# Kernel tuning notes

Hardware: AMD Instinct MI355X
Metric: run time of the kernel (lower is better)

## Reference

```python
"""Hybrid diffusion / flow-matching backbone: DEPTH layers of one trunk with two parallel head groups per layer.

Group A is a chunked spatial-gating token MLP (gMLP style); group B is a bidirectional chunked gated linear attention (GLA). Both read the same adaLN-modulated, RMS-normalised input, and their outputs are concatenated into one output projection. The channel mixer is a dense SwiGLU FFN. Sandwich RMSNorm (pre and post) surrounds every sub-layer, and an adaLN gate scales each residual update. Context tokens form an un-noised prefix that runs through the same weights, modulated by c_ctx.

Inputs:
  x      (BATCH, SEQ, D_MODEL)      latent tokens, raster order over a GRID_W-wide grid
  c      (BATCH, D_MODEL)           per-sample conditioning vector
  ctx    (BATCH, CTX_LEN, D_MODEL)  context token sequence
  c_ctx  (D_MODEL,)                 learned conditioning vector for context tokens
  per-layer weights stacked along a leading DEPTH axis
Output: (BATCH, SEQ, D_MODEL) latent stream.
"""
import jax, jax.numpy as jnp
from jax import lax

D_MODEL = 2048
BATCH = 4
SEQ = 4096
DEPTH = 4

GRID_W = 64
CTX_LEN = 256
CHUNK = 128
ROWS_PER_CHUNK = CHUNK // GRID_W
MIX_W = D_MODEL
A_WIDTH = MIX_W // 2
A_HEADS = 8
A_HEAD_DIM = A_WIDTH // A_HEADS
B_WIDTH = MIX_W - A_WIDTH
B_HEADS = 4
B_DV = B_WIDTH // B_HEADS
B_DK = B_DV // 2
B_KEY_W = B_HEADS * B_DK
GATE_RANK = 16
GATE_TAU = 16.0
FFN_HIDDEN = -(-8 * D_MODEL // (3 * 256)) * 256
P_IN = 2 * A_WIDTH + 2 * B_KEY_W + 2 * B_WIDTH + 2 * GATE_RANK
EPS = 1e-6


def rms_norm(x, g):
    xf = x.astype(jnp.float32)
    y = xf * lax.rsqrt(jnp.mean(xf * xf, axis=-1, keepdims=True) + EPS)
    return (y * g.astype(jnp.float32)).astype(x.dtype)


def layer_norm(x, g, b):
    xf = x.astype(jnp.float32)
    mu = jnp.mean(xf, axis=-1, keepdims=True)
    var = jnp.mean(jnp.square(xf - mu), axis=-1, keepdims=True)
    y = (xf - mu) * lax.rsqrt(var + EPS)
    return (y * g.astype(jnp.float32) + b.astype(jnp.float32)).astype(x.dtype)


def modulate(h, shift, scale):
    return h * (1 + scale) + shift


def split_proj(p):
    sizes = (A_WIDTH, A_WIDTH, B_KEY_W, B_KEY_W, B_WIDTH, B_WIDTH, GATE_RANK, GATE_RANK)
    out, start = [], 0
    for s in sizes:
        out.append(p[..., start:start + s])
        start += s
    return out


def spatial_gating(u, v, ln_g, ln_b, w_s, b_s, n_chunks):
    bsz, length, _ = u.shape
    u = jax.nn.gelu(u).reshape(bsz, n_chunks, CHUNK, A_HEADS, A_HEAD_DIM)
    v = jax.nn.gelu(v).reshape(bsz, length, A_HEADS, A_HEAD_DIM)
    v = layer_norm(v, ln_g.reshape(A_HEADS, A_HEAD_DIM), ln_b.reshape(A_HEADS, A_HEAD_DIM))
    v = v.reshape(bsz, n_chunks, CHUNK, A_HEADS, A_HEAD_DIM)
    mixed = jnp.einsum('hij,bnjhd->bnihd', w_s, v) + b_s.T[None, None, :, :, None]
    return (u * mixed).reshape(bsz, length, A_WIDTH)


def gla_prep(q, k, v, d_f, d_b, wd2_f, bd_f, wd2_b, bd_b):
    bsz, length, _ = q.shape
    def heads(t, d):
        return t.astype(jnp.float32).reshape(bsz, length, B_HEADS, d)
    q = heads(q, B_DK) * (B_DK ** -0.5)
    k = heads(k, B_DK)
    v = heads(v, B_DV)
    la_f = heads(jax.nn.log_sigmoid((d_f @ wd2_f + bd_f).astype(jnp.float32)) / GATE_TAU, B_DK)
    la_b = heads(jax.nn.log_sigmoid((d_b @ wd2_b + bd_b).astype(jnp.float32)) / GATE_TAU, B_DK)
    return q, k, v, la_f, la_b


def gla_scan(q, k, v, log_a, s0):
    bsz, length, nh, _ = q.shape
    n = length // CHUNK
    def to_chunks(t):
        return t.reshape(bsz, n, CHUNK, nh, t.shape[-1]).transpose(1, 0, 3, 2, 4)
    tri = jnp.tril(jnp.ones((CHUNK, CHUNK), dtype=bool))[None, None, :, :, None]
    def step(s, inp):
        qc, kc, vc, gc = inp
        b = jnp.cumsum(gc, axis=2)
        b_last = b[:, :, -1:, :]
        rel = jnp.where(tri, b[:, :, :, None, :] - b[:, :, None, :, :], -jnp.inf)
        scores = jnp.einsum('bhid,bhjd,bhijd->bhij', qc, kc, jnp.exp(rel))
        o = jnp.einsum('bhij,bhje->bhie', scores, vc) + jnp.einsum('bhid,bhde->bhie', qc * jnp.exp(b), s)
        s = jnp.exp(b_last[:, :, 0, :, None]) * s + jnp.einsum('bhjd,bhje->bhde', kc * jnp.exp(b_last - b), vc)
        return s, o
    s_fin, o = lax.scan(step, s0, (to_chunks(q), to_chunks(k), to_chunks(v), to_chunks(log_a)))
    o = o.transpose(1, 0, 3, 2, 4).reshape(bsz, length, nh, -1)
    return o, s_fin


def bidir_gla(px, pc):
    qx, kx, vx, fx, bx = px
    qc, kc, vc, fc, bc = pc
    s0 = jnp.zeros((qx.shape[0], B_HEADS, B_DK, B_DV), jnp.float32)
    flip = lambda t: jnp.flip(t, axis=1)
    oc_f, sc_f = gla_scan(qc, kc, vc, fc, s0)
    ox_f, _ = gla_scan(qx, kx, vx, fx, sc_f)
    oc_b, sc_b = gla_scan(flip(qc), flip(kc), flip(vc), flip(bc), s0)
    ox_b, _ = gla_scan(flip(qx), flip(kx), flip(vx), flip(bx), sc_b)
    return ox_f + flip(ox_b), oc_f + flip(oc_b)


def gla_out(o, g, out_g):
    bsz, length = o.shape[:2]
    y = o * lax.rsqrt(jnp.mean(o * o, axis=-1, keepdims=True) + EPS) * out_g.astype(jnp.float32).reshape(B_HEADS, B_DV)
    return y.reshape(bsz, length, B_WIDTH).astype(g.dtype) * jax.nn.silu(g)


def swiglu(h, w_in, w_out):
    a, b = jnp.split(h @ w_in, 2, axis=-1)
    return (jax.nn.silu(a) * b) @ w_out


def trunk_layer(x, xc, c_act, cc_act, w_mod, b_mod, g_pre_mix, g_post_mix, g_pre_ffn, g_post_ffn, w_in, ln_g, ln_b, w_s, b_s, wd2_f, bd_f, wd2_b, bd_b, out_g, w_out, w_ffn_in, w_ffn_out, rows, update_ctx):
    mod_x = jnp.split((c_act @ w_mod + b_mod)[:, None, :], 6, axis=-1)
    mod_c = jnp.split(cc_act @ w_mod + b_mod, 6, axis=-1)
    hx = modulate(rms_norm(x, g_pre_mix), mod_x[0], mod_x[1])
    hc = modulate(rms_norm(xc, g_pre_mix), mod_c[0], mod_c[1])
    ux, vx, qx, kx, vvx, gx, dfx, dbx = split_proj(hx @ w_in)
    uc, vc, qc, kc, vvc, gc, dfc, dbc = split_proj(hc @ w_in)
    gla_x, gla_c = bidir_gla(gla_prep(qx, kx, vvx, dfx, dbx, wd2_f, bd_f, wd2_b, bd_b),
                             gla_prep(qc, kc, vvc, dfc, dbc, wd2_f, bd_f, wd2_b, bd_b))
    a_x = spatial_gating(ux, vx, ln_g, ln_b, w_s, b_s, rows // ROWS_PER_CHUNK)
    y_x = jnp.concatenate([a_x, gla_out(gla_x, gx, out_g)], axis=-1) @ w_out
    x = x + mod_x[2] * rms_norm(y_x, g_post_mix)
    f_x = swiglu(modulate(rms_norm(x, g_pre_ffn), mod_x[3], mod_x[4]), w_ffn_in, w_ffn_out)
    x = x + mod_x[5] * rms_norm(f_x, g_post_ffn)
    if update_ctx:
        a_c = spatial_gating(uc, vc, ln_g, ln_b, w_s, b_s, xc.shape[1] // CHUNK)
        y_c = jnp.concatenate([a_c, gla_out(gla_c, gc, out_g)], axis=-1) @ w_out
        xc = xc + mod_c[2] * rms_norm(y_c, g_post_mix)
        f_c = swiglu(modulate(rms_norm(xc, g_pre_ffn), mod_c[3], mod_c[4]), w_ffn_in, w_ffn_out)
        xc = xc + mod_c[5] * rms_norm(f_c, g_post_ffn)
    return x, xc


def setup_inputs(seed: int = 0) -> dict:
    key = jax.random.key(seed)
    ks = iter(jax.random.split(key, 32))
    f32 = jnp.float32
    def nrm(shape, scale=1.0):
        return jax.random.normal(next(ks), shape, f32) * scale
    def gain(shape):
        return 1.0 + nrm(shape, 0.05)
    L = DEPTH
    return {
        'x': nrm((BATCH, SEQ, D_MODEL)),
        'c': nrm((BATCH, D_MODEL)),
        'ctx': nrm((BATCH, CTX_LEN, D_MODEL)),
        'c_ctx': nrm((D_MODEL,)),
        'w_mod': nrm((L, D_MODEL, 6 * D_MODEL), 0.5 * D_MODEL ** -0.5),
        'b_mod': nrm((L, 6 * D_MODEL), 0.01),
        'g_pre_mix': gain((L, D_MODEL)),
        'g_post_mix': gain((L, D_MODEL)),
        'g_pre_ffn': gain((L, D_MODEL)),
        'g_post_ffn': gain((L, D_MODEL)),
        'w_in': nrm((L, D_MODEL, P_IN), D_MODEL ** -0.5),
        'gmlp_ln_g': gain((L, A_WIDTH)),
        'gmlp_ln_b': nrm((L, A_WIDTH), 0.01),
        'gmlp_ws': nrm((L, A_HEADS, CHUNK, CHUNK), CHUNK ** -0.5),
        'gmlp_bs': gain((L, A_HEADS, CHUNK)),
        'gla_wd2_fwd': nrm((L, GATE_RANK, B_KEY_W), GATE_RANK ** -0.5),
        'gla_bd_fwd': nrm((L, B_KEY_W), 0.1),
        'gla_wd2_bwd': nrm((L, GATE_RANK, B_KEY_W), GATE_RANK ** -0.5),
        'gla_bd_bwd': nrm((L, B_KEY_W), 0.1),
        'gla_out_g': gain((L, B_WIDTH)),
        'w_out': nrm((L, MIX_W, D_MODEL), MIX_W ** -0.5),
        'w_ffn_in': nrm((L, D_MODEL, 2 * FFN_HIDDEN), D_MODEL ** -0.5),
        'w_ffn_out': nrm((L, FFN_HIDDEN, D_MODEL), FFN_HIDDEN ** -0.5),
    }


def reference(x, c, ctx, c_ctx, w_mod, b_mod, g_pre_mix, g_post_mix, g_pre_ffn, g_post_ffn, w_in, gmlp_ln_g, gmlp_ln_b, gmlp_ws, gmlp_bs, gla_wd2_fwd, gla_bd_fwd, gla_wd2_bwd, gla_bd_bwd, gla_out_g, w_out, w_ffn_in, w_ffn_out):
    rows = x.shape[1] // GRID_W
    c_act = jax.nn.silu(c)
    cc_act = jax.nn.silu(c_ctx)
    xc = ctx
    for i in range(DEPTH):
        x, xc = trunk_layer(x, xc, c_act, cc_act, w_mod[i], b_mod[i], g_pre_mix[i], g_post_mix[i], g_pre_ffn[i], g_post_ffn[i], w_in[i], gmlp_ln_g[i], gmlp_ln_b[i], gmlp_ws[i], gmlp_bs[i], gla_wd2_fwd[i], gla_bd_fwd[i], gla_wd2_bwd[i], gla_bd_bwd[i], gla_out_g[i], w_out[i], w_ffn_in[i], w_ffn_out[i], rows, i < DEPTH - 1)
    return x
```

## Files before the change

### kernel.hip

```cpp
#include <hip/hip_runtime.h>
#include <cstdio>
#include <cstdint>
namespace pg8 {
#define PG8_LAS __attribute__((address_space(3)))
typedef unsigned short bf16_t;
typedef short bf16x8 __attribute__((ext_vector_type(8)));
typedef float f32x4 __attribute__((ext_vector_type(4)));
typedef unsigned u32x4 __attribute__((ext_vector_type(4)));
constexpr int BM = 256, BK = 64, HALF = 128, HTB = HALF * BK * 2  , STAGE_BYTES = 8 * HTB, NXCD = 8, WGM = 8;

__host__ __device__ __forceinline__ int lds_byte(int r, int c) { const int st = (r >> 4) * 2 + (c >> 5), rr = r & 15, cc = c & 31, ob = rr * 64 + cc * 2; return st * 1024 + (ob ^ (((ob >> 9) & 1) << 5)); }
__host__ __device__ __forceinline__ void stage_rc(int b, int& R, int& C) { const int st = b / 1024, sb = b % 1024, swz = sb ^ (((sb >> 9) & 1) << 5); R = (st >> 1) * 16 + swz / 64; C = (st & 1) * 32 + (swz % 64) / 2; }
__host__ __device__ __forceinline__ int perm32(int rho) { const int n = rho >> 4, i = rho & 15; return 8 * (i >> 2) + 4 * n + (i & 3); }

struct Unit { int pm, pn, koff, ks; };
struct Gemm { const bf16_t* A; const bf16_t* Bt; int M, N, K, ld; };

struct StaticOrder {
    int nM, nN, nwg, G, c;
    __host__ __device__ void init(int M, int N, int G_, int c_) { nM = M / BM; nN = N / BM; nwg = nM * nN; G = G_; c = c_; }
    __host__ __device__ bool next(int i, Unit& u) const {
        const long L = (long)i * G + c; if (L >= nwg) return false;
        int wgid = (int)L; { const int q = nwg / NXCD, r = nwg % NXCD, xcd = wgid % NXCD, off = wgid / NXCD; wgid = (xcd < r ? xcd * (q + 1) : r * (q + 1) + (xcd - r) * q) + off; }
        const int nig = WGM * nN, gid = wgid / nig, fm = gid * WGM, gsz = (nM - fm) < WGM ? (nM - fm) : WGM;
        u.pm = fm + ((wgid % nig) % gsz); u.pn = (wgid % nig) / gsz; u.koff = 0; u.ks = 0; return true;
    }
    __device__ __forceinline__ void a_ready(const Unit&) const {}
    __device__ __forceinline__ void done(const Unit&) const {}
    __device__ __forceinline__ int nt(int full) const { return full; }
};
struct SplitOrder {
    int nN, ntiles, c, kt0, ktn;
    __host__ __device__ void init(int nM, int nN_, int KT, int c_) { nN = nN_; ntiles = nM * nN_; c = c_; const int ks = c / ntiles, base = (KT / 8) & ~1, rem = KT - 8 * base, nbig = rem / 2;
        ktn = base + (ks >= 8 - nbig ? 2 : 0); kt0 = ks * base + (ks > 8 - nbig ? 2 * (ks - (8 - nbig)) : 0); }
    __host__ __device__ bool next(int i, Unit& u) const { if (i != 0 || c >= 8 * ntiles) return false; const int t = c % ntiles; u.pm = t / nN; u.pn = t % nN; u.ks = c / ntiles; u.koff = kt0 * BK * 2; return true; }
    __device__ __forceinline__ void a_ready(const Unit&) const {}
    __device__ __forceinline__ void done(const Unit&) const {}
    __device__ __forceinline__ int nt(int) const { return ktn; }
};


__device__ __forceinline__ unsigned cvt_pk_bf16(float lo, float hi) { unsigned r; asm volatile("v_cvt_pk_bf16_f32 %0, %1, %2" : "=v"(r) : "v"(lo), "v"(hi)); return r; }
__device__ __forceinline__ float fast_sigmoid(float x) { return __builtin_amdgcn_rcpf(1.0f + __builtin_amdgcn_exp2f(-1.4426950408889634f * x)); }
__device__ __forceinline__ float gelu_tanh(float x) { const float y = 1.5957691216057308f * (x + 0.044715f * x * x * x); return x * fast_sigmoid(y); }
__device__ __forceinline__ float silu_f(float x) { return x * fast_sigmoid(x); }

struct EpiF32 {
    static constexpr bool PERM = false, AFTER_DRAIN = false;
    float* C; int ldc; int pad;
    __device__ __forceinline__ void operator()(const f32x4 (&acc)[2][2][4][2], const Unit& u, int wr, int wc, int fr, int fq) const {
        const int row0 = u.pm * BM + wr * 64 + fr, col0 = u.pn * BM + wc * 32 + 4 * fq;
#pragma unroll
        for (int ai = 0; ai < 2; ++ai)
#pragma unroll
            for (int m = 0; m < 4; ++m) { float* rowp = C + (size_t)(row0 + ai * HALF + m * 16) * ldc + col0;
#pragma unroll
                for (int bj = 0; bj < 2; ++bj)
#pragma unroll
                    for (int n = 0; n < 2; ++n) *(f32x4*)(rowp + bj * HALF + n * 16) = acc[ai][bj][m][n]; }
    }
};
struct EpiPartF32 {
    static constexpr bool PERM = false, AFTER_DRAIN = false;
    float* C; int ldc; int pad; size_t split_stride;
    __device__ __forceinline__ void operator()(const f32x4 (&acc)[2][2][4][2], const Unit& u, int wr, int wc, int fr, int fq) const {
        const int row0 = u.pm * BM + wr * 64 + fr, col0 = u.pn * BM + wc * 32 + 4 * fq; float* base = C + (size_t)u.ks * split_stride;
#pragma unroll
        for (int ai = 0; ai < 2; ++ai)
#pragma unroll
            for (int m = 0; m < 4; ++m) { float* rowp = base + (size_t)(row0 + ai * HALF + m * 16) * ldc + col0;
#pragma unroll
                for (int bj = 0; bj < 2; ++bj)
#pragma unroll
                    for (int n = 0; n < 2; ++n) *(f32x4*)(rowp + bj * HALF + n * 16) = acc[ai][bj][m][n]; }
    }
};
struct EpiProj {
    static constexpr bool PERM = true, AFTER_DRAIN = false;
    bf16_t* O; int ldc; int ngelu;
    __device__ __forceinline__ void operator()(const f32x4 (&acc)[2][2][4][2], const Unit& u, int wr, int wc, int fr, int fq) const {
        const int row0 = u.pm * BM + wr * 64 + fr, col0 = u.pn * BM + wc * 32 + 8 * fq;
        const bool act = u.pn < ngelu;
#pragma unroll
        for (int ai = 0; ai < 2; ++ai)
#pragma unroll
            for (int m = 0; m < 4; ++m) { bf16_t* rowp = O + (size_t)(row0 + ai * HALF + m * 16) * ldc + col0;
#pragma unroll
                for (int bj = 0; bj < 2; ++bj) { f32x4 v0 = acc[ai][bj][m][0], v1 = acc[ai][bj][m][1];
                    if (act) {
#pragma unroll
                        for (int j = 0; j < 4; ++j) { v0[j] = gelu_tanh(v0[j]); v1[j] = gelu_tanh(v1[j]); } }
                    u32x4 w; w.x = cvt_pk_bf16(v0[0], v0[1]); w.y = cvt_pk_bf16(v0[2], v0[3]); w.z = cvt_pk_bf16(v1[0], v1[1]); w.w = cvt_pk_bf16(v1[2], v1[3]);
                    *(u32x4*)(rowp + bj * HALF) = w; } }
    }
};
struct EpiSwiglu {
    static constexpr bool PERM = true, AFTER_DRAIN = false;
    bf16_t* O; int ldc; int pad;
    __device__ __forceinline__ void operator()(const f32x4 (&acc)[2][2][4][2], const Unit& u, int wr, int wc, int fr, int fq) const {
        const int row0 = u.pm * BM + wr * 64 + fr, col0 = u.pn * HALF + wc * 32 + 8 * fq;
#pragma unroll
        for (int ai = 0; ai < 2; ++ai)
#pragma unroll
            for (int m = 0; m < 4; ++m) { bf16_t* rowp = O + (size_t)(row0 + ai * HALF + m * 16) * ldc + col0;
                f32x4 h0, h1;
#pragma unroll
                for (int j = 0; j < 4; ++j) { h0[j] = silu_f(acc[ai][0][m][0][j]) * acc[ai][1][m][0][j]; h1[j] = silu_f(acc[ai][0][m][1][j]) * acc[ai][1][m][1][j]; }
                u32x4 w; w.x = cvt_pk_bf16(h0[0], h0[1]); w.y = cvt_pk_bf16(h0[2], h0[3]); w.z = cvt_pk_bf16(h1[0], h1[1]); w.w = cvt_pk_bf16(h1[2], h1[3]);
                *(u32x4*)rowp = w; }
    }
};

template <class Epi, class Sched, bool ALIGN_EPI = false, bool SP2 = false>
__device__ __forceinline__ void gemm_phase(PG8_LAS unsigned char* lds, const Gemm g, const Sched& S, const Epi& E) {
    int tid_o = threadIdx.x; asm volatile("" : "+v"(tid_o));
    const int tid = tid_o, wid = __builtin_amdgcn_readfirstlane(tid >> 6), lane = tid & 63, wr = wid >> 2, wc = wid & 3, fr = lane & 15, fq = lane >> 4;
    const int K = g.ld, nt = S.nt(g.K / BK);
    unsigned voffA[2], voffB[2];
#pragma unroll
    for (int i = 0; i < 2; ++i) { int R, C; stage_rc(tid * 16 + i * 8192, R, C); const int Rb = Epi::PERM ? ((R & ~31) + perm32(R & 31)) : R;
        voffA[i] = (unsigned)(R * K + C) * 2u; voffB[i] = (unsigned)(Rb * K + C) * 2u; }
    const size_t kstep = (size_t)(BK * 2);
    const size_t hstep = (size_t)HALF * K * 2;
    const size_t tstep = 2 * hstep;
    const unsigned ldsw = (unsigned)wid * 1024u;
    const int aoff = lds_byte(wr * 64 + fr, fq * 8), boff = lds_byte(wc * 32 + fr, fq * 8);
#define PG8_SA(b, h) (((b) * 2 + (h)) * HTB)
#define PG8_SB(b, h) ((4 + (b) * 2 + (h)) * HTB)
#define PG8_STAGE(bufoff, gbase, voff) do { _Pragma("unroll") for (int _i = 0; _i < 2; ++_i) \
        __builtin_amdgcn_global_load_lds((const unsigned*)((const char*)(gbase) + (voff)[_i]), (PG8_LAS unsigned*)(lds + (bufoff) + ldsw + _i * 8192), 16, 0, 0); } while (0)
#define PG8_LDA(dst, b, h) do { _Pragma("unroll") for (int m = 0; m < 4; ++m) _Pragma("unroll") for (int k = 0; k < 2; ++k) dst[m][k] = *(const PG8_LAS bf16x8*)(lds + PG8_SA(b, h) + aoff + m * 2048 + k * 1024); } while (0)
#define PG8_LDB(dst, b, h) do { _Pragma("unroll") for (int n = 0; n < 2; ++n) _Pragma("unroll") for (int k = 0; k < 2; ++k) dst[n][k] = *(const PG8_LAS bf16x8*)(lds + PG8_SB(b, h) + boff + n * 2048 + k * 1024); } while (0)
#define PG8_MMA(ai, bj, At, Bt) do { __builtin_amdgcn_s_setprio(1); _Pragma("unroll") for (int m = 0; m < 4; ++m) _Pragma("unroll") for (int n = 0; n < 2; ++n) _Pragma("unroll") for (int k = 0; k < 2; ++k) \
        acc[ai][bj][m][n] = __builtin_amdgcn_mfma_f32_16x16x32_bf16(Bt[n][k], At[m][k], acc[ai][bj][m][n], 0, 0, 0); __builtin_amdgcn_s_setprio(0); } while (0)
#define PG8_WAIT_V(n) asm volatile("s_waitcnt vmcnt(" #n ")" ::: "memory")
#define PG8_WAIT_L(n) asm volatile("s_waitcnt lgkmcnt(" #n ")" ::: "memory")
#define PG8_BAR __builtin_amdgcn_s_barrier()
#define PG8_SCHED __builtin_amdgcn_sched_barrier(0)
    Unit cur, nxt; int ui = 0;
    if (!S.next(0, cur)) return;
    f32x4 acc[2][2][4][2];
#pragma unroll
    for (int a = 0; a < 2; ++a)
#pragma unroll
        for (int b = 0; b < 2; ++b)
#pragma unroll
            for (int m = 0; m < 4; ++m)
#pragma unroll
                for (int n = 0; n < 2; ++n) acc[a][b][m][n] = (f32x4){0.f, 0.f, 0.f, 0.f};
    bf16x8 At[4][2], B0[2][2], B1[2][2];
    const char* cA = (const char*)g.A + (size_t)cur.pm * tstep + cur.koff; const char* cB = (const char*)g.Bt + (size_t)cur.pn * tstep + cur.koff;
    S.a_ready(cur);
    if constexpr (SP2) {
        PG8_STAGE(PG8_SB(0, 0), cB, voffB); PG8_STAGE(PG8_SB(0, 1), cB + hstep, voffB); PG8_STAGE(PG8_SA(0, 0), cA, voffA); PG8_STAGE(PG8_SA(0, 1), cA + hstep, voffA);
        if (wr == 1) PG8_BAR;
        PG8_WAIT_V(2); PG8_BAR;
        PG8_STAGE(PG8_SB(1, 0), cB + kstep, voffB); PG8_STAGE(PG8_SA(1, 0), cA + kstep, voffA); PG8_STAGE(PG8_SB(1, 1), cB + hstep + kstep, voffB);
        PG8_WAIT_V(6); PG8_BAR;
    } else {
        PG8_STAGE(PG8_SB(0, 0), cB, voffB); PG8_STAGE(PG8_SA(0, 0), cA, voffA); PG8_STAGE(PG8_SB(0, 1), cB + hstep, voffB); PG8_STAGE(PG8_SA(0, 1), cA + hstep, voffA);
        if (wr == 1) PG8_BAR;
        PG8_WAIT_V(4); PG8_BAR;
        PG8_STAGE(PG8_SB(1, 0), cB + kstep, voffB); PG8_STAGE(PG8_SA(1, 0), cA + kstep, voffA); PG8_STAGE(PG8_SB(1, 1), cB + hstep + kstep, voffB);
        PG8_WAIT_V(6); PG8_BAR;
    }
    for (;;) {
        const bool has_next = S.next(ui + 1, nxt);
        const char* nA = has_next ? (const char*)g.A + (size_t)nxt.pm * tstep + nxt.koff : cA; const char* nB = has_next ? (const char*)g.Bt + (size_t)nxt.pn * tstep + nxt.koff : cB;
        for (int t = 0; t < nt; t += 2) {
            const bool last = (t == nt - 2);
            const char* a1 = cA + (size_t)(t + 1) * kstep;
            const char* a2 = last ? nA : cA + (size_t)(t + 2) * kstep; const char* b2 = last ? nB : cB + (size_t)(t + 2) * kstep;
            const char* a3 = a2 + kstep; const char* b3 = b2 + kstep;
            if (last && has_next) S.a_ready(nxt);
            if constexpr (SP2) {
            PG8_LDB(B0, 0, 0); PG8_LDB(B1, 0, 1); PG8_SCHED; PG8_LDA(At, 0, 0); PG8_STAGE(PG8_SA(1, 1), a1 + hstep, voffA);
            PG8_WAIT_V(8); PG8_WAIT_L(0); PG8_BAR; PG8_MMA(0, 0, At, B0); PG8_MMA(0, 1, At, B1); PG8_BAR; PG8_SCHED;
            PG8_LDA(At, 0, 1); PG8_STAGE(PG8_SB(0, 0), b2, voffB); PG8_STAGE(PG8_SB(0, 1), b2 + hstep, voffB); PG8_STAGE(PG8_SA(0, 0), a2, voffA);
            PG8_WAIT_V(8); PG8_WAIT_L(0); PG8_BAR; PG8_MMA(1, 0, At, B0); PG8_MMA(1, 1, At, B1); PG8_BAR; PG8_SCHED;
            PG8_LDB(B0, 1, 0); PG8_LDB(B1, 1, 1); PG8_SCHED; PG8_LDA(At, 1, 0); PG8_STAGE(PG8_SA(0, 1), a2 + hstep, voffA);
            PG8_WAIT_V(8); PG8_WAIT_L(0); PG8_BAR; PG8_MMA(0, 0, At, B0); PG8_MMA(0, 1, At, B1); PG8_BAR; PG8_SCHED;
            PG8_LDA(At, 1, 1); PG8_STAGE(PG8_SB(1, 0), b3, voffB); PG8_STAGE(PG8_SB(1, 1), b3 + hstep, voffB); PG8_STAGE(PG8_SA(1, 0), a3, voffA);
            PG8_WAIT_V(8); PG8_WAIT_L(0); PG8_BAR; PG8_MMA(1, 0, At, B0); PG8_MMA(1, 1, At, B1); PG8_BAR; PG8_SCHED;
            } else {
            PG8_LDB(B0, 0, 0); PG8_SCHED; PG8_LDA(At, 0, 0); PG8_STAGE(PG8_SA(1, 1), a1 + hstep, voffA);
            PG8_WAIT_L(8); PG8_BAR; PG8_WAIT_L(0); PG8_MMA(0, 0, At, B0); PG8_BAR; PG8_SCHED;
            PG8_LDB(B1, 0, 1); PG8_STAGE(PG8_SB(0, 0), b2, voffB);
            PG8_BAR; PG8_WAIT_L(0); PG8_MMA(0, 1, At, B1); PG8_BAR;
            PG8_LDA(At, 0, 1); PG8_STAGE(PG8_SA(0, 0), a2, voffA);
            PG8_BAR; PG8_WAIT_L(0); PG8_MMA(1, 0, At, B0); PG8_BAR; PG8_SCHED;
            PG8_STAGE(PG8_SB(0, 1), b2 + hstep, voffB);
            PG8_WAIT_V(6); PG8_BAR; PG8_MMA(1, 1, At, B1); PG8_BAR;
            PG8_LDB(B0, 1, 0); PG8_SCHED; PG8_LDA(At, 1, 0); PG8_STAGE(PG8_SA(0, 1), a2 + hstep, voffA);
            PG8_WAIT_L(8); PG8_BAR; PG8_WAIT_L(0); PG8_MMA(0, 0, At, B0); PG8_BAR; PG8_SCHED;
            PG8_LDB(B1, 1, 1); PG8_STAGE(PG8_SB(1, 0), b3, voffB);
            PG8_BAR; PG8_WAIT_L(0); PG8_MMA(0, 1, At, B1); PG8_BAR;
            PG8_LDA(At, 1, 1); PG8_STAGE(PG8_SA(1, 0), a3, voffA);
            PG8_BAR; PG8_WAIT_L(0); PG8_MMA(1, 0, At, B0); PG8_BAR; PG8_SCHED;
            PG8_STAGE(PG8_SB(1, 1), b3 + hstep, voffB);
            PG8_WAIT_V(6); PG8_BAR; PG8_MMA(1, 1, At, B1); PG8_BAR;
            }
        }
        if constexpr (ALIGN_EPI) { if (wr == 0) PG8_BAR; }
        if constexpr (!Epi::AFTER_DRAIN) { E(acc, cur, wr, wc, fr, fq); S.done(cur); }
        if (!has_next) break;
#pragma unroll
        for (int a = 0; a < 2; ++a)
#pragma unroll
            for (int b = 0; b < 2; ++b)
#pragma unroll
                for (int m = 0; m < 4; ++m)
#pragma unroll
                    for (int n = 0; n < 2; ++n) acc[a][b][m][n] = (f32x4){0.f, 0.f, 0.f, 0.f};
        cur = nxt; cA = nA; cB = nB; ++ui;
        if constexpr (ALIGN_EPI) { if (wr == 1) PG8_BAR; }
    }
    PG8_WAIT_V(0);
    if constexpr (!ALIGN_EPI) { if (wr == 0) PG8_BAR; }
    PG8_BAR;
    if constexpr (Epi::AFTER_DRAIN) { E.fused(acc, cur, wr, wc, fr, fq, lds, wid, lane); S.done(cur); }
#undef PG8_SA
#undef PG8_SB
#undef PG8_STAGE
#undef PG8_LDA
#undef PG8_LDB
#undef PG8_MMA
#undef PG8_WAIT_V
#undef PG8_WAIT_L
#undef PG8_BAR
#undef PG8_SCHED
}
}
#define XB_TMO      128
#define XB_XCNT(j)  (256  + 64 * (j))
#define XB_XSUB(j)  (1280 + 64 * (j))
#define XB_XGEN(j)  (2304 + 64 * (j))
#define XB_TOP      3328
#define XB_TOPGEN   3392
#define XCD_BAR_WORDS 3456
#define XB_SPIN_CAP (1u << 18)
#define LAS __attribute__((address_space(3)))

__device__ __forceinline__ unsigned xb_ld(unsigned* p)              { return __hip_atomic_load(p, __ATOMIC_RELAXED, __HIP_MEMORY_SCOPE_AGENT); }
__device__ __forceinline__ unsigned xb_add(unsigned* p, unsigned v) { return __hip_atomic_fetch_add(p, v, __ATOMIC_RELAXED, __HIP_MEMORY_SCOPE_AGENT); }
__device__ __forceinline__ unsigned xb_xcc_id() { return (unsigned)__builtin_amdgcn_s_getreg((3 << 11) | 20) & 0xFu; }
#define XB_SPIN(cond, bar) do { unsigned _sp = 0; while (cond) { __builtin_amdgcn_s_sleep(1); \
    if ((++_sp & 255u) == 0u) { if (xb_ld(&(bar)[XB_TMO])) break; if (_sp > XB_SPIN_CAP) { atomicAdd(&(bar)[XB_TMO], 1u); break; } } } } while (0)

struct XcdBarrier {
    unsigned* bar; unsigned x;
    volatile LAS unsigned* st;
};

__device__ __forceinline__ XcdBarrier xcd_barrier_post(unsigned* bar, volatile LAS unsigned* st) {
    XcdBarrier b; b.bar = bar; b.x = xb_xcc_id(); b.st = st;
    if (threadIdx.x == 0) (void)xb_add(&bar[XB_XCNT(b.x)], 1u);
    return b;
}
__device__ __forceinline__ void xcd_barrier_complete(unsigned* bar, unsigned x, unsigned& nloc, unsigned& nx) {
    const unsigned G = gridDim.x * gridDim.y * gridDim.z;
    unsigned sum, cnt, mine, sp = 0u;
    for (;;) {
        sum = 0u; cnt = 0u; mine = 0u;
#pragma unroll
        for (unsigned j = 0; j < 16; ++j) { const unsigned c = xb_ld(&bar[XB_XCNT(j)]); sum += c; cnt += (c > 0u) ? 1u : 0u; mine = (j == x) ? c : mine; }
        if (sum == G) break;
        __builtin_amdgcn_s_sleep(1);
        if ((++sp & 255u) == 0u) { if (xb_ld(&bar[XB_TMO])) break; if (sp > XB_SPIN_CAP) { atomicAdd(&bar[XB_TMO], 1u); break; } }
    }
    nloc = mine > 0u ? mine : 1u; nx = cnt > 0u ? cnt : 1u;
}

__device__ __forceinline__ void xcd_barrier(const XcdBarrier& b) {
    asm volatile("s_waitcnt vmcnt(0)" ::: "memory");
    __syncthreads();
    if (threadIdx.x == 0) {
        unsigned* bar = b.bar;
        __builtin_amdgcn_s_waitcnt(0);
        unsigned nloc = b.st[0], nx = b.st[1];
        if (nloc == 0u) { xcd_barrier_complete(bar, b.x, nloc, nx); b.st[0] = nloc; b.st[1] = nx; }
        const unsigned old = xb_add(&bar[XB_XSUB(b.x)], 1u);
        const unsigned gen = old / nloc;
        if (old + 1u == (gen + 1u) * nloc) {
            __builtin_amdgcn_fence(__ATOMIC_RELEASE, "agent");
            asm volatile("s_waitcnt vmcnt(0)" ::: "memory");
            const unsigned og = xb_add(&bar[XB_TOP], 1u);
            const unsigned tg = og / nx;
            if (og + 1u == (tg + 1u) * nx) xb_add(&bar[XB_TOPGEN], 1u);
            else XB_SPIN(xb_ld(&bar[XB_TOPGEN]) == tg, bar);
            __builtin_amdgcn_fence(__ATOMIC_ACQUIRE, "agent");
            xb_add(&bar[XB_XGEN(b.x)], 1u);
            asm volatile("s_waitcnt vmcnt(0)" ::: "memory");
        } else {
            XB_SPIN(xb_ld(&bar[XB_XGEN(b.x)]) == gen, bar);
            __builtin_amdgcn_fence(__ATOMIC_ACQUIRE, "agent");
            asm volatile("s_waitcnt vmcnt(0)" ::: "memory");
        }
    }
    __syncthreads();
}

typedef unsigned short bf16;
typedef float f32x4 __attribute__((ext_vector_type(4)));
typedef unsigned u32x4 __attribute__((ext_vector_type(4)));
typedef unsigned u32x2 __attribute__((ext_vector_type(2)));
constexpr int D = 2048, NB = 4, SEQ = 4096, NL = 4, CTX = 256, CH = 128;
constexpr int MX = NB * SEQ, MC = NB * CTX, M = MX + MC;
constexpr int PIN = 5152, NP = 5376, FF = 5632, NMOD = 6 * D;
constexpr int C_U = 0, C_V = 1024, C_Q = 2048, C_K = 2560, C_VV = 3072, C_G = 4096, C_DF = 5120, C_DB = 5136;
constexpr int NCHUNK = M / CH;
constexpr float EPS = 1e-6f;
constexpr size_t MiB = 1u << 20;
constexpr size_t WS_CTL = 0, WS_MOD = 1 * MiB, ZERO_BYTES = 2 * MiB, WS_WIN = 2 * MiB, WS_WOUT = WS_WIN + 84 * MiB, WS_WFI = WS_WOUT + 32 * MiB, WS_WFO = WS_WFI + 176 * MiB,
                 WS_X = WS_WFO + 88 * MiB, WS_H = WS_X + 136 * MiB, WS_P = WS_H + 68 * MiB, WS_CAT = WS_P + 179 * MiB, WS_Y = WS_CAT + 68 * MiB, WS_HID = WS_Y + 136 * MiB,
                 WS_DS = WS_HID + 187 * MiB, WS_SP = WS_DS + 136 * MiB, WS_DEC = WS_SP + 68 * MiB, WS_WSB = WS_DEC + 1 * MiB, WS_QK = WS_WSB + 1 * MiB, WS_YP = WS_QK + 68 * MiB, WS_END = WS_YP + 64 * MiB;
static_assert((size_t)NL * NP * D * 2 <= 84 * MiB && (size_t)NL * 2 * FF * D * 2 <= 176 * MiB && (size_t)NL * D * FF * 2 <= 88 * MiB && (size_t)M * NP * 2 <= 179 * MiB && (size_t)M * FF * 2 <= 187 * MiB, "ws map");
constexpr int CW_BAR = 4096;
constexpr int LDS_BYTES = 163840, MISC_OFF = LDS_BYTES - 256;

__device__ __forceinline__ float bf2f(bf16 b) { return __uint_as_float(((unsigned)b) << 16); }
__device__ __forceinline__ unsigned f2bf(float f) { unsigned u = __float_as_uint(f); return (u + 0x7fffu + ((u >> 16) & 1u)) >> 16; }
__device__ __forceinline__ unsigned pk2(float lo, float hi) { return f2bf(lo) | (f2bf(hi) << 16); }
__device__ __forceinline__ float wave_sum(float v) {
#pragma unroll
    for (int o = 1; o < 64; o <<= 1) v += __shfl_xor(v, o);
    return v;
}
__device__ __forceinline__ float sigmoid_acc(float x) { return 1.0f / (1.0f + __expf(-x)); }
__device__ __forceinline__ float silu_acc(float x) { return x * sigmoid_acc(x); }
__device__ __forceinline__ float log_sigmoid(float z) { return fminf(z, 0.f) - log1pf(__expf(-fabsf(z))); }
__device__ __forceinline__ int mod_row(int row) { return row < MX ? row / SEQ : NB; }
#define LDS_WAIT() asm volatile("s_waitcnt lgkmcnt(0)" ::: "memory")


__device__ __forceinline__ int map_col(int mode, int r) {
    if (mode == 0) return r;
    if (mode == 1) return r < PIN ? r : -1;
    const int pn = r >> 8, rr = r & 255; return rr < 128 ? pn * 128 + rr : FF + pn * 128 + (rr - 128);
}
__device__ __forceinline__ void transpose_item(const float* W, int K, int Nsrc, bf16* T, int n0, int c0, int k0, LAS float* scr, int lane) {
    if (c0 >= 0) {
#pragma unroll 8
        for (int i = 0; i < 32; ++i) { const int kk = 2 * i + (lane >> 5); scr[kk * 33 + (lane & 31)] = __builtin_nontemporal_load(W + (size_t)(k0 + kk) * Nsrc + c0 + (lane & 31)); }
    } else {
#pragma unroll 8
        for (int i = 0; i < 32; ++i) { const int kk = 2 * i + (lane >> 5); scr[kk * 33 + (lane & 31)] = 0.f; }
    }
    LDS_WAIT(); asm volatile("" ::: "memory");
    const int c = lane & 7;
#pragma unroll
    for (int j = 0; j < 4; ++j) { const int n = (lane >> 3) + 8 * j; const LAS float* s = scr + (8 * c) * 33 + n;
        u32x4 o; o.x = pk2(s[0 * 33], s[1 * 33]); o.y = pk2(s[2 * 33], s[3 * 33]); o.z = pk2(s[4 * 33], s[5 * 33]); o.w = pk2(s[6 * 33], s[7 * 33]);
        __builtin_nontemporal_store(o, (u32x4*)(T + (size_t)(n0 + n) * K + k0 + 8 * c)); }
    LDS_WAIT(); asm volatile("" ::: "memory");
}
__device__ __forceinline__ void conv_matrix(const float* W, bf16* T, int K, int Nsrc, int Ndst, int mode, int& it0, int gw, int ngw, LAS float* scr, int lane) {
    const int nblk = Ndst / 32, per_layer = (K / 64) * nblk, total = NL * per_layer;
    int first = ((gw - it0) % ngw + ngw) % ngw;
    for (int it = first; it < total; it += ngw) {
        const int l = it / per_layer, r = it % per_layer, kb = r / nblk, nb = r % nblk;
        transpose_item(W + (size_t)l * K * Nsrc, K, Nsrc, T + (size_t)l * Ndst * K, 32 * nb, map_col(mode, 32 * nb), 64 * kb, scr, lane);
    }
    it0 += total;
}
struct RowArgs { const float* xin_x; const float* xin_c; const float* YP; const bf16* Y; float* X; float* out; bf16* H; const float* modA; const float* modB; const float* gA; const float* gB; int mode; int write_h; int to_out; int pad; };
__device__ __forceinline__ void row_vectors(const RowArgs& a, LAS float* VEC, int tid) {
    for (int i = tid; i < 5 * (D / 4); i += 512) { const int r = i / (D / 4), c = (i % (D / 4)) * 4;
        if (a.mode != 0) { const f32x4 m = *(const f32x4*)(a.modA + (size_t)r * NMOD + (a.mode == 1 ? 2 : 5) * D + c), g = *(const f32x4*)(a.gA + c); *(LAS f32x4*)(VEC + (r * 3 + 0) * D + c) = m * g; }
        if (a.write_h) { const float* msh = (a.mode == 1 ? a.modA + (size_t)r * NMOD + 3 * D : a.modB + (size_t)r * NMOD);
            const f32x4 sh = *(const f32x4*)(msh + c), sc = *(const f32x4*)(msh + D + c), g = *(const f32x4*)(a.gB + c);
            *(LAS f32x4*)(VEC + (r * 3 + 1) * D + c) = g * (sc + 1.0f); *(LAS f32x4*)(VEC + (r * 3 + 2) * D + c) = sh; } }
}
__device__ __forceinline__ const float* row_xsrc(const RowArgs& a, int row) {
    return (a.mode == 2 || a.xin_x == nullptr) ? a.X + (size_t)row * D : (row < MX ? a.xin_x + (size_t)row * D : a.xin_c + (size_t)(row - MX) * D);
}
__device__ __forceinline__ void row_finish(const RowArgs& a, int row, int lane, f32x4 (&x)[8], const f32x4 (&y)[8], const LAS float* VEC) {
    const LAS float* V0 = VEC + (mod_row(row) * 3) * D + 4 * lane;
    if (a.mode != 0) {
        float ss = 0.f;
#pragma unroll
        for (int j = 0; j < 8; ++j) ss += (y[j][0] * y[j][0] + y[j][1] * y[j][1]) + (y[j][2] * y[j][2] + y[j][3] * y[j][3]);
        const float rstd = rsqrtf(wave_sum(ss) * (1.f / D) + EPS);
#pragma unroll
        for (int j = 0; j < 8; ++j) { const f32x4 mg = *(const LAS f32x4*)(V0 + 256 * j); x[j] = x[j] + mg * (y[j] * rstd); }
        float* dst = (a.to_out && row < MX) ? a.out + (size_t)row * D : a.X + (size_t)row * D;
        if (!(a.to_out && row >= MX)) {
#pragma unroll
            for (int j = 0; j < 8; ++j) __builtin_nontemporal_store(x[j], (f32x4*)(dst + 4 * lane + 256 * j)); }
    }
    if (a.write_h) {
        float ss = 0.f;
#pragma unroll
        for (int j = 0; j < 8; ++j) ss += (x[j][0] * x[j][0] + x[j][1] * x[j][1]) + (x[j][2] * x[j][2] + x[j][3] * x[j][3]);
        const float rstd = rsqrtf(wave_sum(ss) * (1.f / D) + EPS);
        bf16* hr = a.H + (size_t)row * D;
#pragma unroll
        for (int j = 0; j < 8; ++j) { const f32x4 gs = *(const LAS f32x4*)(V0 + D + 256 * j), sh = *(const LAS f32x4*)(V0 + 2 * D + 256 * j);
            const f32x4 h = (x[j] * rstd) * gs + sh; u32x2 w; w.x = pk2(h[0], h[1]); w.y = pk2(h[2], h[3]); *(u32x2*)(hr + 4 * lane + 256 * j) = w; }
    }
}
__device__ __forceinline__ void row_pass(const RowArgs& a, int row, int lane, const LAS float* VEC) {
    const float* xsrc = row_xsrc(a, row);
    f32x4 x[8], y[8];
#pragma unroll
    for (int j = 0; j < 8; ++j) x[j] = __builtin_nontemporal_load((const f32x4*)(xsrc + 4 * lane + 256 * j));
    if (a.mode != 0) {
        if (a.YP != nullptr && row >= MX) {
            const float* yp = a.YP + (size_t)(row - MX) * D + 4 * lane;
#pragma unroll
            for (int j = 0; j < 8; ++j) { f32x4 s = *(const f32x4*)(yp + 256 * j);
#pragma unroll 1
                for (int k = 1; k < 8; ++k) s += *(const f32x4*)(yp + (size_t)k * MC * D + 256 * j);
                y[j] = s; }
        } else {
            const bf16* yr = a.Y + (size_t)row * D;
#pragma unroll
            for (int j = 0; j < 8; ++j) { const u32x2 yw = *(const u32x2*)(yr + 4 * lane + 256 * j); y[j] = (f32x4){__uint_as_float(yw.x << 16), __uint_as_float(yw.x & 0xffff0000u), __uint_as_float(yw.y << 16), __uint_as_float(yw.y & 0xffff0000u)}; }
        }
    } else {
#pragma unroll
        for (int j = 0; j < 8; ++j) y[j] = (f32x4){0.f, 0.f, 0.f, 0.f};
    }
    row_finish(a, row, lane, x, y, VEC);
}
__device__ __forceinline__ void row_pass2(const RowArgs& a, int r0, int r1, int lane, const LAS float* VEC) {
    const float* xs0 = row_xsrc(a, r0); const float* xs1 = row_xsrc(a, r1);
    f32x4 x0[8], x1[8]; u32x2 w0[8], w1[8];
#pragma unroll
    for (int j = 0; j < 8; ++j) { x0[j] = __builtin_nontemporal_load((const f32x4*)(xs0 + 4 * lane + 256 * j)); x1[j] = __builtin_nontemporal_load((const f32x4*)(xs1 + 4 * lane + 256 * j)); }
    if (a.mode != 0) {
#pragma unroll
        for (int j = 0; j < 8; ++j) { w0[j] = __builtin_nontemporal_load((const u32x2*)(a.Y + (size_t)r0 * D + 4 * lane + 256 * j)); w1[j] = __builtin_nontemporal_load((const u32x2*)(a.Y + (size_t)r1 * D + 4 * lane + 256 * j)); }
    } else {
#pragma unroll
        for (int j = 0; j < 8; ++j) { w0[j] = (u32x2){0u, 0u}; w1[j] = (u32x2){0u, 0u}; }
    }
    { f32x4 y[8];
#pragma unroll
      for (int j = 0; j < 8; ++j) y[j] = (f32x4){__uint_as_float(w0[j].x << 16), __uint_as_float(w0[j].x & 0xffff0000u), __uint_as_float(w0[j].y << 16), __uint_as_float(w0[j].y & 0xffff0000u)};
      row_finish(a, r0, lane, x0, y, VEC); }
    { f32x4 y[8];
#pragma unroll
      for (int j = 0; j < 8; ++j) y[j] = (f32x4){__uint_as_float(w1[j].x << 16), __uint_as_float(w1[j].x & 0xffff0000u), __uint_as_float(w1[j].y << 16), __uint_as_float(w1[j].y & 0xffff0000u)};
      row_finish(a, r1, lane, x1, y, VEC); }
}
__device__ __forceinline__ void row_phase(const RowArgs& a, int nrows, LAS unsigned char* lds, int tid, int lane, int gw, int ngw) {
    LAS float* VEC = (LAS float*)lds;
    row_vectors(a, VEC, tid);
    __syncthreads();
    for (int r0 = gw; r0 < nrows; r0 += 2 * ngw) { const int r1 = r0 + ngw;
        if (r1 < MX) row_pass2(a, r0, r1, lane, VEC);
        else { row_pass(a, r0, lane, VEC); if (r1 < nrows) row_pass(a, r1, lane, VEC); } }
    __syncthreads();
}

__device__ __forceinline__ void gmlp_unit_simple(const bf16* P, bf16* CAT, const float* ln_g, const float* ln_b, const float* ws, const float* bs, int cid, int h, LAS float* vln, int tid) {
    { const int j = tid >> 2, qd = tid & 3; const bf16* vp = P + (size_t)(cid * CH + j) * NP + C_V + h * 128 + qd * 32;
      float v[32]; float s = 0.f;
#pragma unroll
      for (int i = 0; i < 4; ++i) { const u32x4 w = *(const u32x4*)(vp + 8 * i);
#pragma unroll
          for (int e = 0; e < 4; ++e) { v[8 * i + 2 * e] = __uint_as_float(w[e] << 16); v[8 * i + 2 * e + 1] = __uint_as_float(w[e] & 0xffff0000u); } }
#pragma unroll
      for (int i = 0; i < 32; ++i) s += v[i];
      s += __shfl_xor(s, 1); s += __shfl_xor(s, 2); const float mu = s * (1.f / 128.f); float q = 0.f;
#pragma unroll
      for (int i = 0; i < 32; ++i) { v[i] -= mu; q += v[i] * v[i]; }
      q += __shfl_xor(q, 1); q += __shfl_xor(q, 2); const float rstd = rsqrtf(q * (1.f / 128.f) + EPS);
#pragma unroll
      for (int i = 0; i < 32; ++i) { const int d = qd * 32 + i; vln[j * CH + d] = v[i] * rstd * ln_g[h * 128 + d] + ln_b[h * 128 + d]; } }
    __syncthreads();
    const int d = tid & 127, ig = __builtin_amdgcn_readfirstlane(tid >> 7);
    for (int ii = 0; ii < 32; ++ii) { const int i = ig * 32 + ii; const float* wr = ws + ((size_t)h * CH + i) * CH; float acc = 0.f;
#pragma unroll 16
        for (int j = 0; j < CH; ++j) acc += wr[j] * vln[j * CH + d];
        const size_t row = (size_t)cid * CH + i; const float u = bf2f(P[row * NP + C_U + h * 128 + d]);
        CAT[row * D + h * 128 + d] = (bf16)f2bf(u * (acc + bs[h * CH + i])); }
    __syncthreads();
}


typedef short bf16x8 __attribute__((ext_vector_type(8)));
typedef short s16x4 __attribute__((ext_vector_type(4)));
typedef short v4i16_t __attribute__((ext_vector_type(4)));
constexpr int PQ = 288, PV = 544;
constexpr int L_QT = 0, L_KT = 36864, L_ST = 0, L_V = 73728, L_DF = 143360, L_TOT = 151552;
__device__ __forceinline__ s16x4 tr_read(const LAS unsigned char* p) { return __builtin_bit_cast(s16x4, __builtin_amdgcn_ds_read_tr16_b64_v4i16((LAS v4i16_t*)p)); }
__device__ __forceinline__ bf16x8 cat8(s16x4 lo, s16x4 hi) { return (bf16x8){lo[0], lo[1], lo[2], lo[3], hi[0], hi[1], hi[2], hi[3]}; }
__device__ __forceinline__ float logsig_fast(float z) { return fminf(z, 0.f) - __logf(1.0f + __expf(-fabsf(z))); }
__device__ __forceinline__ f32x4 mfma16(bf16x8 a, bf16x8 b, f32x4 c) { return __builtin_amdgcn_mfma_f32_16x16x32_bf16(a, b, c, 0, 0, 0); }

__device__ __forceinline__ void v_tile_issue(const bf16* P, int cid, int h, u32x4 (&vr)[8], int tid) {
#pragma unroll
    for (int i = 0; i < 8; ++i) { const int idx = tid + 512 * i, row = idx >> 5, ch = idx & 31; vr[i] = *(const u32x4*)(P + (size_t)(cid * CH + row) * NP + C_VV + h * 256 + ch * 8); }
}
__device__ __forceinline__ void v_tile_park(const u32x4 (&vr)[8], LAS unsigned char* V, int tid) {
#pragma unroll
    for (int i = 0; i < 8; ++i) { const int idx = tid + 512 * i, row = idx >> 5, ch = idx & 31; *(LAS u32x4*)(V + row * PV + ch * 16) = vr[i]; }
}
__device__ __forceinline__ void gla_prep(const bf16* P, const float* wd2, const float* bd, float* dec_out, int cid, int h, int dir, LAS unsigned char* lds, int tid) {
    LAS float* DF = (LAS float*)(lds + L_DF); LAS float* TOT = (LAS float*)(lds + L_TOT);
    LAS bf16* QT = (LAS bf16*)(lds + L_QT); LAS bf16* KT = (LAS bf16*)(lds + L_KT);
    asm volatile("" : "+v"(tid));
    const int d = tid & 127, seg = tid >> 7;
    u32x4 rk[4], rq[4];
#pragma unroll
    for (int i = 0; i < 4; ++i) { const int idx = tid + 512 * i, row = idx >> 4, ch = idx & 15; const bf16* pr = P + (size_t)(cid * CH + row) * NP + h * 128 + ch * 8;
        rk[i] = *(const u32x4*)(pr + C_K); rq[i] = *(const u32x4*)(pr + C_Q); }
    { const int j = tid >> 2, r0 = (tid & 3) * 4; const u32x2 w = *(const u32x2*)(P + (size_t)(cid * CH + j) * NP + (dir ? C_DB : C_DF) + r0);
      const f32x4 f = {__uint_as_float(w.x << 16), __uint_as_float(w.x & 0xffff0000u), __uint_as_float(w.y << 16), __uint_as_float(w.y & 0xffff0000u)}; *(LAS f32x4*)(DF + j * 16 + r0) = f; }
    float wd[16];
#pragma unroll
    for (int r = 0; r < 16; ++r) wd[r] = wd2[r * 512 + h * 128 + d];
    const float bdv = bd[h * 128 + d];
    __syncthreads();
    float bl[32]; float run = 0.f;
#pragma unroll
    for (int jj = 0; jj < 32; ++jj) { const int pos = 32 * seg + jj, j = dir ? 127 - pos : pos; const LAS f32x4* dfp = (const LAS f32x4*)(DF + j * 16);
        const f32x4 a = dfp[0], b = dfp[1], c = dfp[2], e = dfp[3];
        float z = bdv;
        z += a[0] * wd[0]; z += a[1] * wd[1]; z += a[2] * wd[2]; z += a[3] * wd[3]; z += b[0] * wd[4]; z += b[1] * wd[5]; z += b[2] * wd[6]; z += b[3] * wd[7];
        z += c[0] * wd[8]; z += c[1] * wd[9]; z += c[2] * wd[10]; z += c[3] * wd[11]; z += e[0] * wd[12]; z += e[1] * wd[13]; z += e[2] * wd[14]; z += e[3] * wd[15];
        run += logsig_fast(z) * (1.f / 16.f); bl[jj] = run; }
    TOT[seg * 128 + d] = run;
#pragma unroll
    for (int i = 0; i < 4; ++i) { const int idx = tid + 512 * i, row = idx >> 4, ch = idx & 15;
        *(LAS u32x4*)((LAS unsigned char*)KT + row * PQ + ch * 16) = rk[i]; *(LAS u32x4*)((LAS unsigned char*)QT + row * PQ + ch * 16) = rq[i]; }
    __syncthreads();
    float off = 0.f, tot = 0.f;
#pragma unroll
    for (int s = 0; s < 4; ++s) { const float t = TOT[s * 128 + d]; tot += t; off += (s < seg) ? t : 0.f; }
    if (seg == 0) { const float dc = __expf(tot); dec_out[d] = dc; DF[d] = dc; }
#pragma unroll
    for (int jj = 0; jj < 32; ++jj) { const int pos = 32 * seg + jj, j = dir ? 127 - pos : pos; const float b = bl[jj] + off;
        const float k = bf2f(KT[j * (PQ / 2) + d]), q = bf2f(QT[j * (PQ / 2) + d]), eb = __expf(b);
        QT[j * (PQ / 2) + d] = (bf16)f2bf(q * 0.08838834764831845f * eb); KT[j * (PQ / 2) + d] = (bf16)f2bf(k * __builtin_amdgcn_rcpf(eb)); }
}
__device__ __forceinline__ void gla_g1_unit(const bf16* P, const float* wd2, const float* bd, bf16* DS, float* DEC, bf16* QKG, int cid, int h, int dir, LAS unsigned char* lds, int tid, int lane, int wave) {
    const int unit = (cid * 4 + h) * 2 + dir;
    asm volatile("" : "+v"(tid));
    u32x4 vr[8]; v_tile_issue(P, cid, h, vr, tid);
    gla_prep(P, wd2, bd, DEC + (size_t)unit * 128, cid, h, dir, lds, tid);
    v_tile_park(vr, lds + L_V, tid);
    __syncthreads();
    int t2 = tid; asm volatile("" : "+v"(t2)); (void)lane;
    const int wdb = wave >> 1, we = wave & 1, g = (t2 >> 4) & 3, li = t2 & 15, q = li >> 2, p = li & 3;
    const LAS unsigned char* QT = lds + L_QT; const LAS unsigned char* KT = lds + L_KT; const LAS unsigned char* V = lds + L_V;
    { bf16* dst = QKG + (size_t)unit * 32768;
#pragma unroll
      for (int i = 0; i < 4; ++i) { const int idx = t2 + 512 * i, row = idx >> 4, ch = idx & 15;
          *(u32x4*)(dst + row * 128 + ch * 8) = *(const LAS u32x4*)(QT + row * PQ + ch * 16); *(u32x4*)(dst + 16384 + row * 128 + ch * 8) = *(const LAS u32x4*)(KT + row * PQ + ch * 16); } }
    f32x4 acc[2][8];
#pragma unroll
    for (int dt = 0; dt < 2; ++dt)
#pragma unroll
        for (int et = 0; et < 8; ++et) acc[dt][et] = (f32x4){0.f, 0.f, 0.f, 0.f};
#pragma unroll
    for (int ks = 0; ks < 4; ++ks) { const int row = 32 * ks + 8 * g + q;
        bf16x8 X[2], Y[8];
#pragma unroll
        for (int dt = 0; dt < 2; ++dt) X[dt] = cat8(tr_read(KT + row * PQ + (32 * wdb + 16 * dt + 4 * p) * 2), tr_read(KT + (row + 4) * PQ + (32 * wdb + 16 * dt + 4 * p) * 2));
#pragma unroll
        for (int et = 0; et < 8; ++et) Y[et] = cat8(tr_read(V + row * PV + (128 * we + 16 * et + 4 * p) * 2), tr_read(V + (row + 4) * PV + (128 * we + 16 * et + 4 * p) * 2));
#pragma unroll
        for (int et = 0; et < 8; ++et) { acc[0][et] = mfma16(X[0], Y[et], acc[0][et]); acc[1][et] = mfma16(X[1], Y[et], acc[1][et]); } }
    const LAS float* DECL = (const LAS float*)(lds + L_DF);
#pragma unroll
    for (int dt = 0; dt < 2; ++dt) { const int d0 = 32 * wdb + 16 * dt + 4 * g; const f32x4 dc = *(const LAS f32x4*)(DECL + d0);
#pragma unroll
        for (int et = 0; et < 8; ++et) { const int e = 128 * we + 16 * et + li; const f32x4 v = acc[dt][et] * dc; u32x2 w; w.x = pg8::cvt_pk_bf16(v[0], v[1]); w.y = pg8::cvt_pk_bf16(v[2], v[3]); *(u32x2*)(DS + ((size_t)unit * 256 + e) * 128 + d0) = w; } }
    __syncthreads();
}
__device__ __forceinline__ int gla_chain_cid(int s, int b, int dir) { return dir ? (s < 2 ? 128 + 2 * b + (1 - s) : 32 * b + 31 - (s - 2)) : (s < 2 ? 128 + 2 * b + s : 32 * b + (s - 2)); }
__device__ __forceinline__ void gla_g2_item(const bf16* DS, const float* DEC, bf16* SP, int item) {
    const int chain = item >> 13, ed = item & 8191, b = chain >> 3, h = (chain >> 1) & 3, dir = chain & 1, e = ed >> 5, d0 = (ed & 31) * 4;
    f32x4 S = {0.f, 0.f, 0.f, 0.f};
#pragma unroll 2
    for (int s = 0; s < 34; ++s) { const int cid = gla_chain_cid(s, b, dir), unit = (cid * 4 + h) * 2 + dir; const size_t off = ((size_t)unit * 256 + e) * 128 + d0;
        const f32x4 dec = *(const f32x4*)(DEC + (size_t)unit * 128 + d0); const u32x2 dw = *(const u32x2*)(DS + off);
        const f32x4 ds = {__uint_as_float(dw.x << 16), __uint_as_float(dw.x & 0xffff0000u), __uint_as_float(dw.y << 16), __uint_as_float(dw.y & 0xffff0000u)};
        u32x2 w; w.x = pk2(S[0], S[1]); w.y = pk2(S[2], S[3]); *(u32x2*)(SP + off) = w;
        S = dec * S + ds; }
}
__device__ __forceinline__ void qk_issue(const bf16* QKG, int unit, u32x4 (&r)[8], int tid) {
#pragma unroll
    for (int i = 0; i < 8; ++i) r[i] = *(const u32x4*)(QKG + (size_t)unit * 32768 + (size_t)(tid + 512 * i) * 8);
}
__device__ __forceinline__ void qk_park(const u32x4 (&r)[8], LAS unsigned char* lds, int tid) {
#pragma unroll
    for (int i = 0; i < 8; ++i) { const int idx = tid + 512 * i; *(LAS u32x4*)(lds + L_QT + (idx >> 4) * PQ + (idx & 15) * 16) = r[i]; }
}
__device__ __forceinline__ void gla_g3_unit(const bf16* P, const bf16* QKG, const bf16* SP, const float* out_g, bf16* CAT, int cid, int h, LAS unsigned char* lds, int tid, int lane, int wave) {
    asm volatile("" : "+v"(tid));
    const int w = wave; (void)lane;
    const LAS unsigned char* QT = lds + L_QT; const LAS unsigned char* KT = lds + L_KT; LAS unsigned char* ST = lds + L_ST; const LAS unsigned char* V = lds + L_V;
    static_assert(L_KT == L_QT + 128 * PQ, "q~ and k~ tiles are adjacent");
    { u32x4 vr[8], qk[8]; v_tile_issue(P, cid, h, vr, tid); qk_issue(QKG, (cid * 4 + h) * 2, qk, tid); v_tile_park(vr, lds + L_V, tid); qk_park(qk, lds, tid); }
    __syncthreads();
    f32x4 o[16];
#pragma unroll
    for (int et = 0; et < 16; ++et) o[et] = (f32x4){0.f, 0.f, 0.f, 0.f};
    u32x4 qk1[8];
#pragma unroll
    for (int dir = 0; dir < 2; ++dir) {
        const int unit = (cid * 4 + h) * 2 + dir;
        int t2 = tid; asm volatile("" : "+v"(t2));
        const int g = (t2 >> 4) & 3, li = t2 & 15, q = li >> 2, p = li & 3;
        u32x4 sp[8];
#pragma unroll
        for (int i = 0; i < 8; ++i) sp[i] = *(const u32x4*)(SP + (size_t)unit * 32768 + (size_t)(tid + 512 * i) * 8);
        bf16x8 Yq[4];
#pragma unroll
        for (int ks = 0; ks < 4; ++ks) Yq[ks] = *(const LAS bf16x8*)(QT + (16 * w + li) * PQ + (32 * ks + 8 * g) * 2);
        bf16x8 Pf[4];
#pragma unroll
        for (int kp = 0; kp < 4; ++kp) {
            f32x4 s0 = {0.f, 0.f, 0.f, 0.f}, s1 = {0.f, 0.f, 0.f, 0.f};
            const int t0 = 2 * kp, t1 = 2 * kp + 1;
            const bool a0 = dir ? (t0 >= w) : (t0 <= w), a1 = dir ? (t1 >= w) : (t1 <= w);
            if (a0 && a1) {
                bf16x8 K0[4], K1[4];
#pragma unroll
                for (int ks = 0; ks < 4; ++ks) { K0[ks] = *(const LAS bf16x8*)(KT + (16 * t0 + li) * PQ + (32 * ks + 8 * g) * 2); K1[ks] = *(const LAS bf16x8*)(KT + (16 * t1 + li) * PQ + (32 * ks + 8 * g) * 2); }
#pragma unroll
                for (int ks = 0; ks < 4; ++ks) { s0 = mfma16(K0[ks], Yq[ks], s0); s1 = mfma16(K1[ks], Yq[ks], s1); }
            } else if (a0) {
                bf16x8 K0[4];
#pragma unroll
                for (int ks = 0; ks < 4; ++ks) K0[ks] = *(const LAS bf16x8*)(KT + (16 * t0 + li) * PQ + (32 * ks + 8 * g) * 2);
#pragma unroll
                for (int ks = 0; ks < 4; ++ks) s0 = mfma16(K0[ks], Yq[ks], s0);
            } else if (a1) {
                bf16x8 K1[4];
#pragma unroll
                for (int ks = 0; ks < 4; ++ks) K1[ks] = *(const LAS bf16x8*)(KT + (16 * t1 + li) * PQ + (32 * ks + 8 * g) * 2);
#pragma unroll
                for (int ks = 0; ks < 4; ++ks) s1 = mfma16(K1[ks], Yq[ks], s1);
            }
            if (t0 == w) {
#pragma unroll
                for (int r = 0; r < 4; ++r) { const bool keep = dir ? (4 * g + r >= li) : (4 * g + r <= li); s0[r] = keep ? s0[r] : 0.f; } }
            if (t1 == w) {
#pragma unroll
                for (int r = 0; r < 4; ++r) { const bool keep = dir ? (4 * g + r >= li) : (4 * g + r <= li); s1[r] = keep ? s1[r] : 0.f; } }
            u32x4 pw; pw.x = pg8::cvt_pk_bf16(s0[0], s0[1]); pw.y = pg8::cvt_pk_bf16(s0[2], s0[3]); pw.z = pg8::cvt_pk_bf16(s1[0], s1[1]); pw.w = pg8::cvt_pk_bf16(s1[2], s1[3]);
            Pf[kp] = __builtin_bit_cast(bf16x8, pw);
        }
#pragma unroll
        for (int kp = 0; kp < 4; ++kp) {
            const bool act = dir ? (2 * kp + 1 >= w) : (2 * kp <= w);
            if (act) {
#pragma unroll
                for (int hf = 0; hf < 2; ++hf) {
                    bf16x8 Xv[8];
#pragma unroll
                    for (int i = 0; i < 8; ++i) { const int et = 8 * hf + i; Xv[i] = cat8(tr_read(V + (32 * kp + 4 * g + q) * PV + (16 * et + 4 * p) * 2), tr_read(V + (32 * kp + 16 + 4 * g + q) * PV + (16 * et + 4 * p) * 2)); }
#pragma unroll
                    for (int i = 0; i < 8; ++i) o[8 * hf + i] = mfma16(Xv[i], Pf[kp], o[8 * hf + i]);
                }
            }
        }
        __syncthreads();
#pragma unroll
        for (int i = 0; i < 8; ++i) { const int idx = tid + 512 * i; *(LAS u32x4*)(ST + (idx >> 4) * PQ + (idx & 15) * 16) = sp[i]; }
        if (dir == 0) qk_issue(QKG, unit + 1, qk1, tid);
        __syncthreads();
#pragma unroll
        for (int ks = 0; ks < 4; ++ks)
#pragma unroll
            for (int hf = 0; hf < 2; ++hf) {
                bf16x8 Xs[8];
#pragma unroll
                for (int i = 0; i < 8; ++i) Xs[i] = *(const LAS bf16x8*)(ST + (16 * (8 * hf + i) + li) * PQ + (32 * ks + 8 * g) * 2);
#pragma unroll
                for (int i = 0; i < 8; ++i) o[8 * hf + i] = mfma16(Xs[i], Yq[ks], o[8 * hf + i]);
            }
        __syncthreads();
        if (dir == 0) { qk_park(qk1, lds, tid); __syncthreads(); }
    }
    int t3 = tid; asm volatile("" : "+v"(t3));
    const int g = (t3 >> 4) & 3, li = t3 & 15;
    float ss = 0.f;
#pragma unroll
    for (int et = 0; et < 16; ++et) ss += (o[et][0] * o[et][0] + o[et][1] * o[et][1]) + (o[et][2] * o[et][2] + o[et][3] * o[et][3]);
    ss += __shfl_xor(ss, 16); ss += __shfl_xor(ss, 32);
    const float rstd = rsqrtf(ss * (1.f / 256.f) + EPS);
    const size_t row = (size_t)cid * CH + 16 * w + li;
#pragma unroll
    for (int et = 0; et < 16; ++et) { const int e0 = h * 256 + 16 * et + 4 * g; const f32x4 gg = *(const f32x4*)(out_g + e0); const u32x2 gw = *(const u32x2*)(P + row * NP + C_G + e0);
        const float g0 = __uint_as_float(gw.x << 16), g1 = __uint_as_float(gw.x & 0xffff0000u), g2 = __uint_as_float(gw.y << 16), g3 = __uint_as_float(gw.y & 0xffff0000u);
        u32x2 ow; ow.x = pk2(o[et][0] * rstd * gg[0] * silu_acc(g0), o[et][1] * rstd * gg[1] * silu_acc(g1)); ow.y = pk2(o[et][2] * rstd * gg[2] * silu_acc(g2), o[et][3] * rstd * gg[3] * silu_acc(g3));
        *(u32x2*)(CAT + row * D + 1024 + e0) = ow; }
}

__device__ __forceinline__ void gmlp_unit_fast(const bf16* P, bf16* CAT, const float* ln_g, const float* ln_b, const bf16* WSB, const float* bs, int cid, int h, LAS unsigned char* lds, int tid, int wave) {
    asm volatile("" : "+v"(tid));
    LAS unsigned char* VL = lds;
    const int g = (tid >> 4) & 3, li = tid & 15, q = li >> 2, p = li & 3, w = wave;
    const size_t row = (size_t)cid * CH + 16 * w + li;
    bf16x8 Yw[4]; u32x2 uw[8];
#pragma unroll
    for (int ks = 0; ks < 4; ++ks) Yw[ks] = *(const bf16x8*)(WSB + ((size_t)(h * CH + 16 * w + li)) * CH + 32 * ks + 8 * g);
#pragma unroll
    for (int dt = 0; dt < 8; ++dt) uw[dt] = *(const u32x2*)(P + row * NP + C_U + h * 128 + 16 * dt + 4 * g);
    const float bsv = bs[h * CH + 16 * w + li];
    { const int j = tid >> 2, qd = tid & 3; const bf16* vp = P + (size_t)(cid * CH + j) * NP + C_V + h * 128 + qd * 32;
      float v[32]; float s = 0.f;
#pragma unroll
      for (int i = 0; i < 4; ++i) { const u32x4 w = *(const u32x4*)(vp + 8 * i);
#pragma unroll
          for (int e = 0; e < 4; ++e) { v[8 * i + 2 * e] = __uint_as_float(w[e] << 16); v[8 * i + 2 * e + 1] = __uint_as_float(w[e] & 0xffff0000u); } }
#pragma unroll
      for (int i = 0; i < 32; ++i) s += v[i];
      s += __shfl_xor(s, 1); s += __shfl_xor(s, 2); const float mu = s * (1.f / 128.f); float q = 0.f;
#pragma unroll
      for (int i = 0; i < 32; ++i) { v[i] -= mu; q += v[i] * v[i]; }
      q += __shfl_xor(q, 1); q += __shfl_xor(q, 2); const float rstd = rsqrtf(q * (1.f / 128.f) + EPS);
      const float* gp = ln_g + h * 128 + qd * 32; const float* bp = ln_b + h * 128 + qd * 32;
#pragma unroll
      for (int i = 0; i < 4; ++i) { const f32x4 g0 = *(const f32x4*)(gp + 8 * i), g1 = *(const f32x4*)(gp + 8 * i + 4), b0 = *(const f32x4*)(bp + 8 * i), b1 = *(const f32x4*)(bp + 8 * i + 4);
          u32x4 o; o.x = pk2(v[8 * i + 0] * rstd * g0[0] + b0[0], v[8 * i + 1] * rstd * g0[1] + b0[1]); o.y = pk2(v[8 * i + 2] * rstd * g0[2] + b0[2], v[8 * i + 3] * rstd * g0[3] + b0[3]);
          o.z = pk2(v[8 * i + 4] * rstd * g1[0] + b1[0], v[8 * i + 5] * rstd * g1[1] + b1[1]); o.w = pk2(v[8 * i + 6] * rstd * g1[2] + b1[2], v[8 * i + 7] * rstd * g1[3] + b1[3]);
          *(LAS u32x4*)(VL + j * PQ + (qd * 32 + 8 * i) * 2) = o; } }
    __syncthreads();
    f32x4 acc[8];
#pragma unroll
    for (int dt = 0; dt < 8; ++dt) acc[dt] = (f32x4){0.f, 0.f, 0.f, 0.f};
#pragma unroll
    for (int ks = 0; ks < 4; ++ks) {
        bf16x8 X[8];
#pragma unroll
        for (int dt = 0; dt < 8; ++dt) X[dt] = cat8(tr_read(VL + (32 * ks + 8 * g + q) * PQ + (16 * dt + 4 * p) * 2), tr_read(VL + (32 * ks + 8 * g + q + 4) * PQ + (16 * dt + 4 * p) * 2));
#pragma unroll
        for (int dt = 0; dt < 8; ++dt) acc[dt] = mfma16(X[dt], Yw[ks], acc[dt]);
    }
#pragma unroll
    for (int dt = 0; dt < 8; ++dt) { const int c0 = h * 128 + 16 * dt + 4 * g;
        const float u0 = __uint_as_float(uw[dt].x << 16), u1 = __uint_as_float(uw[dt].x & 0xffff0000u), u2 = __uint_as_float(uw[dt].y << 16), u3 = __uint_as_float(uw[dt].y & 0xffff0000u);
        u32x2 ow; ow.x = pk2(u0 * (acc[dt][0] + bsv), u1 * (acc[dt][1] + bsv)); ow.y = pk2(u2 * (acc[dt][2] + bsv), u3 * (acc[dt][3] + bsv));
        *(u32x2*)(CAT + row * D + c0) = ow; }
    __syncthreads();
}

constexpr int NPH = 2 + 9 * NL;
struct Args { const float* in[23]; float* out; unsigned char* ws; int ph_lo, ph_hi, li, pad; };

#ifndef DUP_MASK
#define DUP_MASK 0
#endif
#define REP(bit) for (int rep_ = 0; rep_ < (((DUP_MASK) >> (bit)) & 1) + 1; ++rep_)
#define IN(k) (lo <= (k) && (k) < hi)
#define PHASE_IDS() int tid = tid0; asm volatile("" : "+v"(tid)); const int lane = tid & 63, wave = __builtin_amdgcn_readfirstlane(tid >> 6), gw = bid * 8 + wave, ngw = G * 8; (void)lane; (void)gw; (void)ngw
#define SEAM(k) do { if (IN(k) && IN((k) + 1)) xcd_barrier(bar); } while (0)
template <int l> __device__ __forceinline__ void run_layer(const Args& a, LAS unsigned char* lds, const XcdBarrier& bar, int tid0, int G, int bid, int lo, int hi) {
    unsigned char* ws = a.ws;
    const float* x = a.in[0]; const float* ctx = a.in[2];
    const float* g_pre_mix = a.in[6]; const float* g_post_mix = a.in[7]; const float* g_pre_ffn = a.in[8]; const float* g_post_ffn = a.in[9];
    const float* ln_g = a.in[11]; const float* ln_b = a.in[12]; const float* gws = a.in[13]; const float* gbs = a.in[14];
    const float* wd2f = a.in[15]; const float* bdf = a.in[16]; const float* wd2b = a.in[17]; const float* bdb = a.in[18];
    const float* out_g = a.in[19];
    float* MOD = (float*)(ws + WS_MOD); bf16* WIN = (bf16*)(ws + WS_WIN); bf16* WOUT = (bf16*)(ws + WS_WOUT); bf16* WFI = (bf16*)(ws + WS_WFI); bf16* WFO = (bf16*)(ws + WS_WFO);
    float* X = (float*)(ws + WS_X); bf16* H = (bf16*)(ws + WS_H); bf16* P = (bf16*)(ws + WS_P); bf16* CAT = (bf16*)(ws + WS_CAT); bf16* Y = (bf16*)(ws + WS_Y); bf16* HID = (bf16*)(ws + WS_HID);
    bf16* DS = (bf16*)(ws + WS_DS); bf16* SP = (bf16*)(ws + WS_SP); float* DEC = (float*)(ws + WS_DEC); bf16* WSB = (bf16*)(ws + WS_WSB); bf16* QKG = (bf16*)(ws + WS_QK); float* YP = (float*)(ws + WS_YP);
        const int pb = 2 + 9 * l;
        constexpr bool LAST = (l == NL - 1);
        constexpr int NCH_OUT = LAST ? MX / CH : NCHUNK, MROWS = LAST ? MX : M;
        const float* modl = MOD + (size_t)l * 5 * NMOD;
        if (IN(pb + 0)) REP(1) { pg8::Gemm g{H, WIN + (size_t)l * NP * D, M, NP, D, D}; pg8::StaticOrder S; S.init(M, NP, G, bid); pg8::EpiProj E{P, NP, 8};
            pg8::gemm_phase<pg8::EpiProj, pg8::StaticOrder, true, true>(lds, g, S, E); }
        SEAM(pb + 0);
        if (IN(pb + 1)) REP(2) { PHASE_IDS();
            for (int u = bid; u < NCH_OUT * 8; u += G)
                gmlp_unit_fast(P, CAT, ln_g + l * 1024, ln_b + l * 1024, WSB + (size_t)l * 8 * CH * CH, gbs + l * 8 * CH, u >> 3, u & 7, lds, tid, wave);
            for (int u = bid; u < NCHUNK * 8; u += G) { const int dir = u & 1, h = (u >> 1) & 3, cid = u >> 3;
                gla_g1_unit(P, (dir ? wd2b : wd2f) + l * 16 * 512, (dir ? bdb : bdf) + l * 512, DS, DEC, QKG, cid, h, dir, lds, tid, lane, wave); }
        }
        SEAM(pb + 1);
        if (IN(pb + 2)) REP(3) { PHASE_IDS();
            for (int it = bid * 512 + tid; it < 32 * 8192; it += G * 512) gla_g2_item(DS, DEC, SP, it);
        }
        SEAM(pb + 2);
        if (IN(pb + 3)) REP(4) { PHASE_IDS();
            for (int u = bid; u < NCH_OUT * 4; u += G)
                gla_g3_unit(P, QKG, SP, out_g + l * 1024, CAT, u >> 2, u & 3, lds, tid, lane, wave);
        }
        SEAM(pb + 3);
        if (IN(pb + 4)) REP(5) { { pg8::Gemm g{CAT, WOUT + (size_t)l * D * D, MX, D, D, D}; pg8::StaticOrder S; S.init(MX, D, G, bid); pg8::EpiProj E{Y, D, 0};
              pg8::gemm_phase<pg8::EpiProj, pg8::StaticOrder, true, true>(lds, g, S, E); }
            if (!LAST) { pg8::Gemm g{CAT + (size_t)MX * D, WOUT + (size_t)l * D * D, MC, D, D, D}; pg8::SplitOrder S; S.init(MC / 256, D / 256, D / 64, bid); pg8::EpiPartF32 E{YP, D, 0, (size_t)MC * D};
              pg8::gemm_phase<pg8::EpiPartF32, pg8::SplitOrder, false, true>(lds, g, S, E); } }
        SEAM(pb + 4);
        if (IN(pb + 5)) { PHASE_IDS();
            RowArgs r{}; r.xin_x = l == 0 ? x : nullptr; r.xin_c = l == 0 ? ctx : nullptr; r.Y = Y; r.YP = LAST ? nullptr : YP; r.X = X; r.H = H; r.modA = modl; r.gA = g_post_mix + l * D; r.gB = g_pre_ffn + l * D; r.mode = 1; r.write_h = 1;
            row_phase(r, MROWS, lds, tid, lane, gw, ngw);
        }
        SEAM(pb + 5);
        if (IN(pb + 6)) REP(6) { pg8::Gemm g{H, WFI + (size_t)l * 2 * FF * D, MROWS, 2 * FF, D, D}; pg8::StaticOrder S; S.init(MROWS, 2 * FF, G, bid); pg8::EpiSwiglu E{HID, FF};
            pg8::gemm_phase<pg8::EpiSwiglu, pg8::StaticOrder, true, true>(lds, g, S, E); }
        SEAM(pb + 6);
        if (IN(pb + 7)) REP(7) { { pg8::Gemm g{HID, WFO + (size_t)l * D * FF, MX, D, FF, FF}; pg8::StaticOrder S; S.init(MX, D, G, bid); pg8::EpiProj E{Y, D, 0};
              pg8::gemm_phase<pg8::EpiProj, pg8::StaticOrder, true, true>(lds, g, S, E); }
            if (!LAST) { pg8::Gemm g{HID + (size_t)MX * FF, WFO + (size_t)l * D * FF, MC, D, FF, FF}; pg8::SplitOrder S; S.init(MC / 256, D / 256, FF / 64, bid); pg8::EpiPartF32 E{YP, D, 0, (size_t)MC * D};
              pg8::gemm_phase<pg8::EpiPartF32, pg8::SplitOrder, false, true>(lds, g, S, E); } }
        SEAM(pb + 7);
        if (IN(pb + 8)) { PHASE_IDS();
            RowArgs r{}; r.Y = Y; r.YP = LAST ? nullptr : YP; r.X = X; r.out = a.out; r.H = H; r.modA = modl; r.modB = modl + 5 * NMOD; r.gA = g_post_ffn + l * D; r.gB = g_pre_mix + (l + 1 < NL ? l + 1 : l) * D; r.mode = 2; r.write_h = (l + 1 < NL); r.to_out = (l + 1 == NL);
            row_phase(r, MROWS, lds, tid, lane, gw, ngw);
        }
        SEAM(pb + 8);
}
__global__ void __launch_bounds__(512, 2) mega(Args a) {
    extern __shared__ __attribute__((aligned(16))) unsigned char lds_raw[];
    LAS unsigned char* lds = (LAS unsigned char*)lds_raw;
    const int tid0 = threadIdx.x;
    const int G = gridDim.x, bid = blockIdx.x;
    volatile LAS unsigned* MISC = (volatile LAS unsigned*)(lds + MISC_OFF);
    if (tid0 < 32) MISC[tid0] = 0u;
    __syncthreads();
    unsigned char* ws = a.ws;
    const int lo = a.ph_lo, hi = a.ph_hi;
    XcdBarrier bar; bar.bar = (unsigned*)(ws + WS_CTL) + CW_BAR + a.li * XCD_BAR_WORDS; bar.x = 0; bar.st = nullptr;
    if (hi - lo > 1) bar = xcd_barrier_post((unsigned*)(ws + WS_CTL) + CW_BAR + a.li * XCD_BAR_WORDS, MISC + 8);
    const float* x = a.in[0]; const float* c = a.in[1]; const float* ctx = a.in[2]; const float* cctx = a.in[3];
    const float* w_mod = a.in[4]; const float* b_mod = a.in[5];
    const float* g_pre_mix = a.in[6]; const float* g_post_mix = a.in[7]; const float* g_pre_ffn = a.in[8]; const float* g_post_ffn = a.in[9];
    const float* w_in = a.in[10]; const float* ln_g = a.in[11]; const float* ln_b = a.in[12]; const float* gws = a.in[13]; const float* gbs = a.in[14];
    const float* wd2f = a.in[15]; const float* bdf = a.in[16]; const float* wd2b = a.in[17]; const float* bdb = a.in[18];
    const float* out_g = a.in[19]; const float* w_out = a.in[20]; const float* w_fi = a.in[21]; const float* w_fo = a.in[22];
    float* MOD = (float*)(ws + WS_MOD); bf16* WIN = (bf16*)(ws + WS_WIN); bf16* WOUT = (bf16*)(ws + WS_WOUT); bf16* WFI = (bf16*)(ws + WS_WFI); bf16* WFO = (bf16*)(ws + WS_WFO);
    float* X = (float*)(ws + WS_X); bf16* H = (bf16*)(ws + WS_H); bf16* P = (bf16*)(ws + WS_P); bf16* CAT = (bf16*)(ws + WS_CAT); bf16* Y = (bf16*)(ws + WS_Y); bf16* HID = (bf16*)(ws + WS_HID);
    bf16* DS = (bf16*)(ws + WS_DS); bf16* SP = (bf16*)(ws + WS_SP); float* DEC = (float*)(ws + WS_DEC); bf16* WSB = (bf16*)(ws + WS_WSB); bf16* QKG = (bf16*)(ws + WS_QK); float* YP = (float*)(ws + WS_YP);

    if (IN(0)) REP(0) { PHASE_IDS();
        LAS float* act = (LAS float*)(lds + 8 * 8448);
        for (int i = tid; i < 5 * D; i += 512) { const int r = i / D, k = i % D; const float v = r < NB ? c[r * D + k] : cctx[k]; act[i] = silu_acc(v); }
        __syncthreads();
        for (int item = wave * G + bid; item < NL * (NMOD / 32); item += ngw) {
            const int cg = item % (NMOD / 32), l = item / (NMOD / 32), kq = lane >> 3;
            const int j = cg * 32 + 4 * (lane & 7);
            const float* w = w_mod + ((size_t)l * D + kq) * NMOD + j;
            f32x4 a0 = {0.f, 0.f, 0.f, 0.f}, a1 = a0, a2 = a0, a3 = a0, a4 = a0;
#pragma unroll 8
            for (int i = 0; i < D / 8; ++i) { const f32x4 xv = __builtin_nontemporal_load((const f32x4*)(w + (size_t)(8 * i) * NMOD)); const int k = 8 * i + kq;
                a0 += xv * act[0 * D + k]; a1 += xv * act[1 * D + k]; a2 += xv * act[2 * D + k]; a3 += xv * act[3 * D + k]; a4 += xv * act[4 * D + k]; }
#pragma unroll
            for (int t = 0; t < 4; ++t) {
#pragma unroll
                for (int o = 8; o < 64; o <<= 1) { a0[t] += __shfl_xor(a0[t], o); a1[t] += __shfl_xor(a1[t], o); a2[t] += __shfl_xor(a2[t], o); a3[t] += __shfl_xor(a3[t], o); a4[t] += __shfl_xor(a4[t], o); } }
            if (kq == 0) { const f32x4 bb = *(const f32x4*)(b_mod + (size_t)l * NMOD + j); float* o = MOD + (size_t)l * 5 * NMOD + j;
                *(f32x4*)(o) = a0 + bb; *(f32x4*)(o + NMOD) = a1 + bb; *(f32x4*)(o + 2 * NMOD) = a2 + bb; *(f32x4*)(o + 3 * NMOD) = a3 + bb; *(f32x4*)(o + 4 * NMOD) = a4 + bb; }
        }
        for (int it = bid * 512 + tid; it < NL * 8 * CH * CH / 8; it += G * 512) { const f32x4 a0 = *(const f32x4*)(gws + (size_t)it * 8), a1 = *(const f32x4*)(gws + (size_t)it * 8 + 4);
            u32x4 o; o.x = pk2(a0[0], a0[1]); o.y = pk2(a0[2], a0[3]); o.z = pk2(a1[0], a1[1]); o.w = pk2(a1[2], a1[3]); *(u32x4*)(WSB + (size_t)it * 8) = o; }
        LAS float* scr = (LAS float*)(lds + wave * 8448);
        int it0 = 0;
        conv_matrix(w_in, WIN, D, PIN, NP, 1, it0, gw, ngw, scr, lane);
        conv_matrix(w_out, WOUT, D, D, D, 0, it0, gw, ngw, scr, lane);
        conv_matrix(w_fi, WFI, D, 2 * FF, 2 * FF, 2, it0, gw, ngw, scr, lane);
        conv_matrix(w_fo, WFO, FF, D, D, 0, it0, gw, ngw, scr, lane);
    }
    SEAM(0);
    if (IN(1)) { PHASE_IDS();
        RowArgs r{}; r.xin_x = x; r.xin_c = ctx; r.X = X; r.H = H; r.modB = MOD; r.gB = g_pre_mix; r.mode = 0; r.write_h = 1;
        row_phase(r, M, lds, tid, lane, gw, ngw);
    }
    SEAM(1);
    run_layer<0>(a, lds, bar, tid0, G, bid, lo, hi);
    run_layer<1>(a, lds, bar, tid0, G, bid, lo, hi);
    run_layer<2>(a, lds, bar, tid0, G, bid, lo, hi);
    run_layer<3>(a, lds, bar, tid0, G, bid, lo, hi);
#undef IN
#undef SEAM
}

#ifndef MK_SPLIT
#define MK_SPLIT 0
#endif
extern "C" void kernel_launch(void* const* d_in, const int* in_sizes, int n_in, void* d_out, int out_size, void* d_ws, size_t ws_size, hipStream_t stream) {
    static int grid = 0;
    if (grid == 0) {
        if (n_in != 23 || ws_size < WS_END || out_size != MX * D) { fprintf(stderr, "kernel_launch: unexpected shapes (n_in %d, ws %zu, out %d)\n", n_in, ws_size, out_size); grid = -1; return; }
        int dev = 0, cus = 0, per_cu = 0;
        if (hipGetDevice(&dev) != hipSuccess || hipDeviceGetAttribute(&cus, hipDeviceAttributeMultiprocessorCount, dev) != hipSuccess) { grid = -1; return; }
        if (hipFuncSetAttribute((const void*)mega, hipFuncAttributeMaxDynamicSharedMemorySize, LDS_BYTES) != hipSuccess) { fprintf(stderr, "kernel_launch: hipFuncSetAttribute failed\n"); grid = -1; return; }
        if (hipOccupancyMaxActiveBlocksPerMultiprocessor(&per_cu, (const void*)mega, 512, LDS_BYTES) != hipSuccess || per_cu < 1) { fprintf(stderr, "kernel_launch: occupancy query says %d\n", per_cu); }
        (void)hipGetLastError();
        grid = cus;
    }
    if (grid < 0) return;
    (void)hipMemsetAsync((char*)d_ws + WS_CTL, 0, ZERO_BYTES, stream);
    Args a{};
    for (int i = 0; i < 23; ++i) a.in[i] = (const float*)d_in[i];
    a.out = (float*)d_out; a.ws = (unsigned char*)d_ws;
#if MK_SPLIT
    for (int p = 0; p < NPH; ++p) { a.ph_lo = p; a.ph_hi = p + 1; a.li = 0; hipLaunchKernelGGL(mega, dim3(grid), dim3(512), LDS_BYTES, stream, a); }
#else
    a.ph_lo = 0; a.ph_hi = NPH; a.li = 0;
    hipLaunchKernelGGL(mega, dim3(grid), dim3(512), LDS_BYTES, stream, a);
#endif
}
```

Before: 7.786 ms.

## Recompute GLA decayed q/k in-place, rebalance gMLP units, vectorize row I/O

The GLA decay prefix is now computed with a small MFMA plus wave-shuffle scan in a shared helper. The output stage recomputes the decay-scaled q and k tiles from P instead of reading a stored QKG buffer, which removes that global write and read. The gMLP chunk units are split across two phases, with block-range partitioning when the grid is 256, to balance them against the GLA stages. Row-pass loads and stores move to 16-byte-per-lane vectors with a new column mapping. A DUP_MASK-gated duplicate row phase writing to scratch buffers is also added, which looks like a probe.

```diff
diff --git a/kernel.hip b/kernel.hip
--- a/kernel.hip
+++ b/kernel.hip
@@ -363,7 +363,7 @@
     }
     it0 += total;
 }
-struct RowArgs { const float* xin_x; const float* xin_c; const float* YP; const bf16* Y; float* X; float* out; bf16* H; const float* modA; const float* modB; const float* gA; const float* gB; int mode; int write_h; int to_out; int pad; };
+struct RowArgs { const float* xin_x; const float* xin_c; const float* YP; const bf16* Y; float* X; float* Xw; float* out; bf16* H; const float* modA; const float* modB; const float* gA; const float* gB; int mode; int write_h; int to_out; int pad; };
 __device__ __forceinline__ void row_vectors(const RowArgs& a, LAS float* VEC, int tid) {
     for (int i = tid; i < 5 * (D / 4); i += 512) { const int r = i / (D / 4), c = (i % (D / 4)) * 4;
         if (a.mode != 0) { const f32x4 m = *(const f32x4*)(a.modA + (size_t)r * NMOD + (a.mode == 1 ? 2 : 5) * D + c), g = *(const f32x4*)(a.gA + c); *(LAS f32x4*)(VEC + (r * 3 + 0) * D + c) = m * g; }
@@ -371,22 +371,31 @@
             const f32x4 sh = *(const f32x4*)(msh + c), sc = *(const f32x4*)(msh + D + c), g = *(const f32x4*)(a.gB + c);
             *(LAS f32x4*)(VEC + (r * 3 + 1) * D + c) = g * (sc + 1.0f); *(LAS f32x4*)(VEC + (r * 3 + 2) * D + c) = sh; } }
 }
-__device__ __forceinline__ const float* row_xsrc(const RowArgs& a, int row) {
-    return (a.mode == 2 || a.xin_x == nullptr) ? a.X + (size_t)row * D : (row < MX ? a.xin_x + (size_t)row * D : a.xin_c + (size_t)(row - MX) * D);
+__device__ __forceinline__ bool row_from_input(const RowArgs& a) { return !(a.mode == 2 || a.xin_x == nullptr); }
+__device__ __forceinline__ f32x4 row_load_x(const RowArgs& a, int row, int off) {
+    if (row_from_input(a)) { const float* p = row < MX ? a.xin_x + (size_t)row * D : a.xin_c + (size_t)(row - MX) * D; return __builtin_nontemporal_load((const f32x4*)(p + off)); }
+    return __builtin_nontemporal_load((const f32x4*)(a.X + (size_t)row * D + off));
+}
+#define RCOL(lane, j) (8 * (lane) + 512 * ((j) >> 1) + 4 * ((j) & 1))
+__device__ __forceinline__ void row_unpack8(const u32x4 w, f32x4& lo, f32x4& hi) {
+    lo = (f32x4){__uint_as_float(w.x << 16), __uint_as_float(w.x & 0xffff0000u), __uint_as_float(w.y << 16), __uint_as_float(w.y & 0xffff0000u)};
+    hi = (f32x4){__uint_as_float(w.z << 16), __uint_as_float(w.z & 0xffff0000u), __uint_as_float(w.w << 16), __uint_as_float(w.w & 0xffff0000u)};
 }
 __device__ __forceinline__ void row_finish(const RowArgs& a, int row, int lane, f32x4 (&x)[8], const f32x4 (&y)[8], const LAS float* VEC) {
-    const LAS float* V0 = VEC + (mod_row(row) * 3) * D + 4 * lane;
+    const LAS float* V0 = VEC + (mod_row(row) * 3) * D;
     if (a.mode != 0) {
         float ss = 0.f;
 #pragma unroll
         for (int j = 0; j < 8; ++j) ss += (y[j][0] * y[j][0] + y[j][1] * y[j][1]) + (y[j][2] * y[j][2] + y[j][3] * y[j][3]);
         const float rstd = rsqrtf(wave_sum(ss) * (1.f / D) + EPS);
 #pragma unroll
-        for (int j = 0; j < 8; ++j) { const f32x4 mg = *(const LAS f32x4*)(V0 + 256 * j); x[j] = x[j] + mg * (y[j] * rstd); }
-        float* dst = (a.to_out && row < MX) ? a.out + (size_t)row * D : a.X + (size_t)row * D;
-        if (!(a.to_out && row >= MX)) {
-#pragma unroll
-            for (int j = 0; j < 8; ++j) __builtin_nontemporal_store(x[j], (f32x4*)(dst + 4 * lane + 256 * j)); }
+        for (int j = 0; j < 8; ++j) { const f32x4 mg = *(const LAS f32x4*)(V0 + RCOL(lane, j)); x[j] = x[j] + mg * (y[j] * rstd); }
+        if (a.to_out) { if (row < MX) {
+#pragma unroll
+            for (int j = 0; j < 8; ++j) __builtin_nontemporal_store(x[j], (f32x4*)(a.out + (size_t)row * D + RCOL(lane, j))); } }
+        else {
+#pragma unroll
+            for (int j = 0; j < 8; ++j) __builtin_nontemporal_store(x[j], (f32x4*)(a.Xw + (size_t)row * D + RCOL(lane, j))); }
     }
     if (a.write_h) {
         float ss = 0.f;
@@ -395,27 +404,28 @@
         const float rstd = rsqrtf(wave_sum(ss) * (1.f / D) + EPS);
         bf16* hr = a.H + (size_t)row * D;
 #pragma unroll
-        for (int j = 0; j < 8; ++j) { const f32x4 gs = *(const LAS f32x4*)(V0 + D + 256 * j), sh = *(const LAS f32x4*)(V0 + 2 * D + 256 * j);
-            const f32x4 h = (x[j] * rstd) * gs + sh; u32x2 w; w.x = pk2(h[0], h[1]); w.y = pk2(h[2], h[3]); *(u32x2*)(hr + 4 * lane + 256 * j) = w; }
+        for (int m = 0; m < 4; ++m) { f32x4 h[2];
+#pragma unroll
+            for (int t = 0; t < 2; ++t) { const int j = 2 * m + t; const f32x4 gs = *(const LAS f32x4*)(V0 + D + RCOL(lane, j)), sh = *(const LAS f32x4*)(V0 + 2 * D + RCOL(lane, j)); h[t] = (x[j] * rstd) * gs + sh; }
+            u32x4 w; w.x = pk2(h[0][0], h[0][1]); w.y = pk2(h[0][2], h[0][3]); w.z = pk2(h[1][0], h[1][1]); w.w = pk2(h[1][2], h[1][3]); *(u32x4*)(hr + 8 * lane + 512 * m) = w; }
     }
 }
 __device__ __forceinline__ void row_pass(const RowArgs& a, int row, int lane, const LAS float* VEC) {
-    const float* xsrc = row_xsrc(a, row);
     f32x4 x[8], y[8];
 #pragma unroll
-    for (int j = 0; j < 8; ++j) x[j] = __builtin_nontemporal_load((const f32x4*)(xsrc + 4 * lane + 256 * j));
+    for (int j = 0; j < 8; ++j) x[j] = row_load_x(a, row, RCOL(lane, j));
     if (a.mode != 0) {
         if (a.YP != nullptr && row >= MX) {
-            const float* yp = a.YP + (size_t)(row - MX) * D + 4 * lane;
-#pragma unroll
-            for (int j = 0; j < 8; ++j) { f32x4 s = *(const f32x4*)(yp + 256 * j);
+            const float* yp = a.YP + (size_t)(row - MX) * D;
+#pragma unroll
+            for (int j = 0; j < 8; ++j) { f32x4 s = *(const f32x4*)(yp + RCOL(lane, j));
 #pragma unroll 1
-                for (int k = 1; k < 8; ++k) s += *(const f32x4*)(yp + (size_t)k * MC * D + 256 * j);
+                for (int k = 1; k < 8; ++k) s += *(const f32x4*)(yp + (size_t)k * MC * D + RCOL(lane, j));
                 y[j] = s; }
         } else {
             const bf16* yr = a.Y + (size_t)row * D;
 #pragma unroll
-            for (int j = 0; j < 8; ++j) { const u32x2 yw = *(const u32x2*)(yr + 4 * lane + 256 * j); y[j] = (f32x4){__uint_as_float(yw.x << 16), __uint_as_float(yw.x & 0xffff0000u), __uint_as_float(yw.y << 16), __uint_as_float(yw.y & 0xffff0000u)}; }
+            for (int m = 0; m < 4; ++m) row_unpack8(*(const u32x4*)(yr + 8 * lane + 512 * m), y[2 * m], y[2 * m + 1]);
         }
     } else {
 #pragma unroll
@@ -424,24 +434,23 @@
     row_finish(a, row, lane, x, y, VEC);
 }
 __device__ __forceinline__ void row_pass2(const RowArgs& a, int r0, int r1, int lane, const LAS float* VEC) {
-    const float* xs0 = row_xsrc(a, r0); const float* xs1 = row_xsrc(a, r1);
-    f32x4 x0[8], x1[8]; u32x2 w0[8], w1[8];
-#pragma unroll
-    for (int j = 0; j < 8; ++j) { x0[j] = __builtin_nontemporal_load((const f32x4*)(xs0 + 4 * lane + 256 * j)); x1[j] = __builtin_nontemporal_load((const f32x4*)(xs1 + 4 * lane + 256 * j)); }
+    f32x4 x0[8], x1[8]; u32x4 w0[4], w1[4];
+#pragma unroll
+    for (int j = 0; j < 8; ++j) { x0[j] = row_load_x(a, r0, RCOL(lane, j)); x1[j] = row_load_x(a, r1, RCOL(lane, j)); }
     if (a.mode != 0) {
 #pragma unroll
-        for (int j = 0; j < 8; ++j) { w0[j] = __builtin_nontemporal_load((const u32x2*)(a.Y + (size_t)r0 * D + 4 * lane + 256 * j)); w1[j] = __builtin_nontemporal_load((const u32x2*)(a.Y + (size_t)r1 * D + 4 * lane + 256 * j)); }
+        for (int m = 0; m < 4; ++m) { w0[m] = __builtin_nontemporal_load((const u32x4*)(a.Y + (size_t)r0 * D + 8 * lane + 512 * m)); w1[m] = __builtin_nontemporal_load((const u32x4*)(a.Y + (size_t)r1 * D + 8 * lane + 512 * m)); }
     } else {
 #pragma unroll
-        for (int j = 0; j < 8; ++j) { w0[j] = (u32x2){0u, 0u}; w1[j] = (u32x2){0u, 0u}; }
+        for (int m = 0; m < 4; ++m) { w0[m] = (u32x4){0u, 0u, 0u, 0u}; w1[m] = (u32x4){0u, 0u, 0u, 0u}; }
     }
     { f32x4 y[8];
 #pragma unroll
-      for (int j = 0; j < 8; ++j) y[j] = (f32x4){__uint_as_float(w0[j].x << 16), __uint_as_float(w0[j].x & 0xffff0000u), __uint_as_float(w0[j].y << 16), __uint_as_float(w0[j].y & 0xffff0000u)};
+      for (int m = 0; m < 4; ++m) row_unpack8(w0[m], y[2 * m], y[2 * m + 1]);
       row_finish(a, r0, lane, x0, y, VEC); }
     { f32x4 y[8];
 #pragma unroll
-      for (int j = 0; j < 8; ++j) y[j] = (f32x4){__uint_as_float(w1[j].x << 16), __uint_as_float(w1[j].x & 0xffff0000u), __uint_as_float(w1[j].y << 16), __uint_as_float(w1[j].y & 0xffff0000u)};
+      for (int m = 0; m < 4; ++m) row_unpack8(w1[m], y[2 * m], y[2 * m + 1]);
       row_finish(a, r1, lane, x1, y, VEC); }
 }
 __device__ __forceinline__ void row_phase(const RowArgs& a, int nrows, LAS unsigned char* lds, int tid, int lane, int gw, int ngw) {
@@ -498,58 +507,62 @@
 #pragma unroll
     for (int i = 0; i < 8; ++i) { const int idx = tid + 512 * i, row = idx >> 5, ch = idx & 31; *(LAS u32x4*)(V + row * PV + ch * 16) = vr[i]; }
 }
-__device__ __forceinline__ void gla_prep(const bf16* P, const float* wd2, const float* bd, float* dec_out, int cid, int h, int dir, LAS unsigned char* lds, int tid) {
-    LAS float* DF = (LAS float*)(lds + L_DF); LAS float* TOT = (LAS float*)(lds + L_TOT);
-    LAS bf16* QT = (LAS bf16*)(lds + L_QT); LAS bf16* KT = (LAS bf16*)(lds + L_KT);
+constexpr int PB = 132;
+__device__ __forceinline__ float gla_decay_tile(const bf16* P, const float* wd2, const float* bd, int cid, int h, int dir, LAS float* B, int wave, int tid) {
     asm volatile("" : "+v"(tid));
-    const int d = tid & 127, seg = tid >> 7;
-    u32x4 rk[4], rq[4];
-#pragma unroll
-    for (int i = 0; i < 4; ++i) { const int idx = tid + 512 * i, row = idx >> 4, ch = idx & 15; const bf16* pr = P + (size_t)(cid * CH + row) * NP + h * 128 + ch * 8;
-        rk[i] = *(const u32x4*)(pr + C_K); rq[i] = *(const u32x4*)(pr + C_Q); }
-    { const int j = tid >> 2, r0 = (tid & 3) * 4; const u32x2 w = *(const u32x2*)(P + (size_t)(cid * CH + j) * NP + (dir ? C_DB : C_DF) + r0);
-      const f32x4 f = {__uint_as_float(w.x << 16), __uint_as_float(w.x & 0xffff0000u), __uint_as_float(w.y << 16), __uint_as_float(w.y & 0xffff0000u)}; *(LAS f32x4*)(DF + j * 16 + r0) = f; }
-    float wd[16];
-#pragma unroll
-    for (int r = 0; r < 16; ++r) wd[r] = wd2[r * 512 + h * 128 + d];
-    const float bdv = bd[h * 128 + d];
-    __syncthreads();
-    float bl[32]; float run = 0.f;
-#pragma unroll
-    for (int jj = 0; jj < 32; ++jj) { const int pos = 32 * seg + jj, j = dir ? 127 - pos : pos; const LAS f32x4* dfp = (const LAS f32x4*)(DF + j * 16);
-        const f32x4 a = dfp[0], b = dfp[1], c = dfp[2], e = dfp[3];
-        float z = bdv;
-        z += a[0] * wd[0]; z += a[1] * wd[1]; z += a[2] * wd[2]; z += a[3] * wd[3]; z += b[0] * wd[4]; z += b[1] * wd[5]; z += b[2] * wd[6]; z += b[3] * wd[7];
-        z += c[0] * wd[8]; z += c[1] * wd[9]; z += c[2] * wd[10]; z += c[3] * wd[11]; z += e[0] * wd[12]; z += e[1] * wd[13]; z += e[2] * wd[14]; z += e[3] * wd[15];
-        run += logsig_fast(z) * (1.f / 16.f); bl[jj] = run; }
-    TOT[seg * 128 + d] = run;
-#pragma unroll
-    for (int i = 0; i < 4; ++i) { const int idx = tid + 512 * i, row = idx >> 4, ch = idx & 15;
-        *(LAS u32x4*)((LAS unsigned char*)KT + row * PQ + ch * 16) = rk[i]; *(LAS u32x4*)((LAS unsigned char*)QT + row * PQ + ch * 16) = rq[i]; }
-    __syncthreads();
-    float off = 0.f, tot = 0.f;
-#pragma unroll
-    for (int s = 0; s < 4; ++s) { const float t = TOT[s * 128 + d]; tot += t; off += (s < seg) ? t : 0.f; }
-    if (seg == 0) { const float dc = __expf(tot); dec_out[d] = dc; DF[d] = dc; }
-#pragma unroll
-    for (int jj = 0; jj < 32; ++jj) { const int pos = 32 * seg + jj, j = dir ? 127 - pos : pos; const float b = bl[jj] + off;
-        const float k = bf2f(KT[j * (PQ / 2) + d]), q = bf2f(QT[j * (PQ / 2) + d]), eb = __expf(b);
-        QT[j * (PQ / 2) + d] = (bf16)f2bf(q * 0.08838834764831845f * eb); KT[j * (PQ / 2) + d] = (bf16)f2bf(k * __builtin_amdgcn_rcpf(eb)); }
-}
-__device__ __forceinline__ void gla_g1_unit(const bf16* P, const float* wd2, const float* bd, bf16* DS, float* DEC, bf16* QKG, int cid, int h, int dir, LAS unsigned char* lds, int tid, int lane, int wave) {
+    const int g = (tid >> 4) & 3, li = tid & 15, dcol = h * 128 + 16 * wave + li;
+    bf16x8 Bw = {0, 0, 0, 0, 0, 0, 0, 0}, A[8];
+    if (g < 2) { u32x4 w; w.x = pk2(wd2[(8 * g + 0) * 512 + dcol], wd2[(8 * g + 1) * 512 + dcol]); w.y = pk2(wd2[(8 * g + 2) * 512 + dcol], wd2[(8 * g + 3) * 512 + dcol]);
+        w.z = pk2(wd2[(8 * g + 4) * 512 + dcol], wd2[(8 * g + 5) * 512 + dcol]); w.w = pk2(wd2[(8 * g + 6) * 512 + dcol], wd2[(8 * g + 7) * 512 + dcol]); Bw = __builtin_bit_cast(bf16x8, w); }
+    const float bdv = bd[dcol];
+    const bf16* dfp = P + (size_t)(cid * CH + li) * NP + (dir ? C_DB : C_DF) + 8 * (g & 1);
+#pragma unroll
+    for (int s = 0; s < 8; ++s) { const int jt = dir ? 7 - s : s; const bf16x8 v = *(const bf16x8*)(dfp + (size_t)(16 * jt) * NP); A[s] = (g < 2) ? v : (bf16x8){0, 0, 0, 0, 0, 0, 0, 0}; }
+    f32x4 bt[8]; float carry = 0.f;
+#pragma unroll
+    for (int s = 0; s < 8; ++s) {
+        const f32x4 z = mfma16(A[s], Bw, (f32x4){0.f, 0.f, 0.f, 0.f});
+        const float l0 = logsig_fast(z[0] + bdv) * (1.f / 16.f), l1 = logsig_fast(z[1] + bdv) * (1.f / 16.f), l2 = logsig_fast(z[2] + bdv) * (1.f / 16.f), l3 = logsig_fast(z[3] + bdv) * (1.f / 16.f);
+        f32x4 pr; float t;
+        if (!dir) { pr[0] = l0; pr[1] = pr[0] + l1; pr[2] = pr[1] + l2; pr[3] = pr[2] + l3; t = pr[3]; }
+        else      { pr[3] = l3; pr[2] = pr[3] + l2; pr[1] = pr[2] + l1; pr[0] = pr[1] + l0; t = pr[0]; }
+        float t2;
+        if (!dir) { const float u1 = __shfl_up(t, 16); const float t1 = t + (g >= 1 ? u1 : 0.f); const float u2 = __shfl_up(t1, 32); t2 = t1 + (g >= 2 ? u2 : 0.f); }
+        else      { const float u1 = __shfl_down(t, 16); const float t1 = t + (g <= 2 ? u1 : 0.f); const float u2 = __shfl_down(t1, 32); t2 = t1 + (g <= 1 ? u2 : 0.f); }
+        const float base = carry + (t2 - t);
+        bt[s] = pr + base;
+        carry += __shfl(t2, dir ? li : li + 48); }
+#pragma unroll
+    for (int s = 0; s < 8; ++s) { const int jt = dir ? 7 - s : s;
+#pragma unroll
+        for (int r = 0; r < 4; ++r) B[(16 * jt + 4 * g + r) * PB + 16 * wave + li] = bt[s][r]; }
+    return carry;
+}
+__device__ __forceinline__ void gla_g1_unit(const bf16* P, const float* wd2, const float* bd, bf16* DS, float* DEC, int cid, int h, int dir, LAS unsigned char* lds, int tid, int lane, int wave) {
     const int unit = (cid * 4 + h) * 2 + dir;
-    asm volatile("" : "+v"(tid));
-    u32x4 vr[8]; v_tile_issue(P, cid, h, vr, tid);
-    gla_prep(P, wd2, bd, DEC + (size_t)unit * 128, cid, h, dir, lds, tid);
+    asm volatile("" : "+v"(tid)); (void)lane;
+    u32x4 vr[8], rk[4]; v_tile_issue(P, cid, h, vr, tid);
+#pragma unroll
+    for (int i = 0; i < 4; ++i) { const int idx = tid + 512 * i, row = idx >> 4, ch = idx & 15; rk[i] = *(const u32x4*)(P + (size_t)(cid * CH + row) * NP + C_K + h * 128 + ch * 8); }
+    LAS float* B = (LAS float*)(lds + L_V); LAS float* DECL = (LAS float*)(lds + L_DF);
+    { const float tot = gla_decay_tile(P, wd2, bd, cid, h, dir, B, wave, tid);
+      if (((tid >> 4) & 3) == 0) { const float dc = __expf(tot); DEC[(size_t)unit * 128 + 16 * wave + (tid & 15)] = dc; DECL[16 * wave + (tid & 15)] = dc; } }
+    __syncthreads();
+    { int t2 = tid; asm volatile("" : "+v"(t2));
+#pragma unroll
+      for (int i = 0; i < 4; ++i) { const int idx = t2 + 512 * i, j = idx >> 4, c = idx & 15;
+          const f32x4 b0 = *(const LAS f32x4*)(B + j * PB + 8 * c), b1 = *(const LAS f32x4*)(B + j * PB + 8 * c + 4);
+          f32x4 k0, k1; row_unpack8(rk[i], k0, k1);
+#pragma unroll
+          for (int t = 0; t < 4; ++t) { k0[t] = k0[t] * __expf(-b0[t]); k1[t] = k1[t] * __expf(-b1[t]); }
+          u32x4 kw; kw.x = pg8::cvt_pk_bf16(k0[0], k0[1]); kw.y = pg8::cvt_pk_bf16(k0[2], k0[3]); kw.z = pg8::cvt_pk_bf16(k1[0], k1[1]); kw.w = pg8::cvt_pk_bf16(k1[2], k1[3]);
+          *(LAS u32x4*)(lds + L_KT + j * PQ + c * 16) = kw; } }
+    __syncthreads();
     v_tile_park(vr, lds + L_V, tid);
     __syncthreads();
-    int t2 = tid; asm volatile("" : "+v"(t2)); (void)lane;
+    int t2 = tid; asm volatile("" : "+v"(t2));
     const int wdb = wave >> 1, we = wave & 1, g = (t2 >> 4) & 3, li = t2 & 15, q = li >> 2, p = li & 3;
-    const LAS unsigned char* QT = lds + L_QT; const LAS unsigned char* KT = lds + L_KT; const LAS unsigned char* V = lds + L_V;
-    { bf16* dst = QKG + (size_t)unit * 32768;
-#pragma unroll
-      for (int i = 0; i < 4; ++i) { const int idx = t2 + 512 * i, row = idx >> 4, ch = idx & 15;
-          *(u32x4*)(dst + row * 128 + ch * 8) = *(const LAS u32x4*)(QT + row * PQ + ch * 16); *(u32x4*)(dst + 16384 + row * 128 + ch * 8) = *(const LAS u32x4*)(KT + row * PQ + ch * 16); } }
+    const LAS unsigned char* KT = lds + L_KT; const LAS unsigned char* V = lds + L_V;
     f32x4 acc[2][8];
 #pragma unroll
     for (int dt = 0; dt < 2; ++dt)
@@ -564,7 +577,6 @@
         for (int et = 0; et < 8; ++et) Y[et] = cat8(tr_read(V + row * PV + (128 * we + 16 * et + 4 * p) * 2), tr_read(V + (row + 4) * PV + (128 * we + 16 * et + 4 * p) * 2));
 #pragma unroll
         for (int et = 0; et < 8; ++et) { acc[0][et] = mfma16(X[0], Y[et], acc[0][et]); acc[1][et] = mfma16(X[1], Y[et], acc[1][et]); } }
-    const LAS float* DECL = (const LAS float*)(lds + L_DF);
 #pragma unroll
     for (int dt = 0; dt < 2; ++dt) { const int d0 = 32 * wdb + 16 * dt + 4 * g; const f32x4 dc = *(const LAS f32x4*)(DECL + d0);
 #pragma unroll
@@ -582,28 +594,42 @@
         u32x2 w; w.x = pk2(S[0], S[1]); w.y = pk2(S[2], S[3]); *(u32x2*)(SP + off) = w;
         S = dec * S + ds; }
 }
-__device__ __forceinline__ void qk_issue(const bf16* QKG, int unit, u32x4 (&r)[8], int tid) {
-#pragma unroll
-    for (int i = 0; i < 8; ++i) r[i] = *(const u32x4*)(QKG + (size_t)unit * 32768 + (size_t)(tid + 512 * i) * 8);
-}
-__device__ __forceinline__ void qk_park(const u32x4 (&r)[8], LAS unsigned char* lds, int tid) {
-#pragma unroll
-    for (int i = 0; i < 8; ++i) { const int idx = tid + 512 * i; *(LAS u32x4*)(lds + L_QT + (idx >> 4) * PQ + (idx & 15) * 16) = r[i]; }
-}
-__device__ __forceinline__ void gla_g3_unit(const bf16* P, const bf16* QKG, const bf16* SP, const float* out_g, bf16* CAT, int cid, int h, LAS unsigned char* lds, int tid, int lane, int wave) {
+__device__ __forceinline__ void gla_g3_unit(const bf16* P, const float* wd2f, const float* bdf, const float* wd2b, const float* bdb, const bf16* SP, const float* out_g, bf16* CAT, int cid, int h, LAS unsigned char* lds, int tid, int lane, int wave) {
     asm volatile("" : "+v"(tid));
     const int w = wave; (void)lane;
     const LAS unsigned char* QT = lds + L_QT; const LAS unsigned char* KT = lds + L_KT; LAS unsigned char* ST = lds + L_ST; const LAS unsigned char* V = lds + L_V;
-    static_assert(L_KT == L_QT + 128 * PQ, "q~ and k~ tiles are adjacent");
-    { u32x4 vr[8], qk[8]; v_tile_issue(P, cid, h, vr, tid); qk_issue(QKG, (cid * 4 + h) * 2, qk, tid); v_tile_park(vr, lds + L_V, tid); qk_park(qk, lds, tid); }
-    __syncthreads();
+    static_assert(L_KT == L_QT + 128 * PQ && 128 * PB * 4 <= 2 * 128 * PQ, "q~ and k~ tiles are adjacent and hold the b tile");
     f32x4 o[16];
 #pragma unroll
     for (int et = 0; et < 16; ++et) o[et] = (f32x4){0.f, 0.f, 0.f, 0.f};
-    u32x4 qk1[8];
 #pragma unroll
     for (int dir = 0; dir < 2; ++dir) {
         const int unit = (cid * 4 + h) * 2 + dir;
+        { u32x4 rk[4], rq[4];
+#pragma unroll
+          for (int i = 0; i < 4; ++i) { const int idx = tid + 512 * i, row = idx >> 4, ch = idx & 15; const bf16* pr = P + (size_t)(cid * CH + row) * NP + h * 128 + ch * 8; rk[i] = *(const u32x4*)(pr + C_K); rq[i] = *(const u32x4*)(pr + C_Q); }
+          LAS float* B = (LAS float*)(lds + L_QT);
+          (void)gla_decay_tile(P, dir ? wd2b : wd2f, dir ? bdb : bdf, cid, h, dir, B, wave, tid);
+          u32x4 vr[8]; if (dir == 0) v_tile_issue(P, cid, h, vr, tid);
+          __syncthreads();
+          u32x4 qw[4], kw[4];
+#pragma unroll
+          for (int i = 0; i < 4; ++i) { const int idx = tid + 512 * i, j = idx >> 4, c = idx & 15;
+              const f32x4 b0 = *(const LAS f32x4*)(B + j * PB + 8 * c), b1 = *(const LAS f32x4*)(B + j * PB + 8 * c + 4);
+              f32x4 q0, q1, k0, k1; row_unpack8(rq[i], q0, q1); row_unpack8(rk[i], k0, k1);
+              f32x4 e0, e1;
+#pragma unroll
+              for (int t = 0; t < 4; ++t) { e0[t] = __expf(b0[t]); e1[t] = __expf(b1[t]); }
+              q0 = q0 * e0 * 0.08838834764831845f; q1 = q1 * e1 * 0.08838834764831845f;
+#pragma unroll
+              for (int t = 0; t < 4; ++t) { k0[t] = k0[t] * __builtin_amdgcn_rcpf(e0[t]); k1[t] = k1[t] * __builtin_amdgcn_rcpf(e1[t]); }
+              qw[i].x = pg8::cvt_pk_bf16(q0[0], q0[1]); qw[i].y = pg8::cvt_pk_bf16(q0[2], q0[3]); qw[i].z = pg8::cvt_pk_bf16(q1[0], q1[1]); qw[i].w = pg8::cvt_pk_bf16(q1[2], q1[3]);
+              kw[i].x = pg8::cvt_pk_bf16(k0[0], k0[1]); kw[i].y = pg8::cvt_pk_bf16(k0[2], k0[3]); kw[i].z = pg8::cvt_pk_bf16(k1[0], k1[1]); kw[i].w = pg8::cvt_pk_bf16(k1[2], k1[3]); }
+          if (dir == 0) v_tile_park(vr, lds + L_V, tid);
+          __syncthreads();
+#pragma unroll
+          for (int i = 0; i < 4; ++i) { const int idx = tid + 512 * i, j = idx >> 4, c = idx & 15; *(LAS u32x4*)(lds + L_QT + j * PQ + c * 16) = qw[i]; *(LAS u32x4*)(lds + L_KT + j * PQ + c * 16) = kw[i]; }
+          __syncthreads(); }
         int t2 = tid; asm volatile("" : "+v"(t2));
         const int g = (t2 >> 4) & 3, li = t2 & 15, q = li >> 2, p = li & 3;
         u32x4 sp[8];
@@ -663,7 +689,6 @@
         __syncthreads();
 #pragma unroll
         for (int i = 0; i < 8; ++i) { const int idx = tid + 512 * i; *(LAS u32x4*)(ST + (idx >> 4) * PQ + (idx & 15) * 16) = sp[i]; }
-        if (dir == 0) qk_issue(QKG, unit + 1, qk1, tid);
         __syncthreads();
 #pragma unroll
         for (int ks = 0; ks < 4; ++ks)
@@ -676,7 +701,6 @@
                 for (int i = 0; i < 8; ++i) o[8 * hf + i] = mfma16(Xs[i], Yq[ks], o[8 * hf + i]);
             }
         __syncthreads();
-        if (dir == 0) { qk_park(qk1, lds, tid); __syncthreads(); }
     }
     int t3 = tid; asm volatile("" : "+v"(t3));
     const int g = (t3 >> 4) & 3, li = t3 & 15;
@@ -769,11 +793,14 @@
         if (IN(pb + 0)) REP(1) { pg8::Gemm g{H, WIN + (size_t)l * NP * D, M, NP, D, D}; pg8::StaticOrder S; S.init(M, NP, G, bid); pg8::EpiProj E{P, NP, 8};
             pg8::gemm_phase<pg8::EpiProj, pg8::StaticOrder, true, true>(lds, g, S, E); }
         SEAM(pb + 0);
+        constexpr int NGM = NCH_OUT * 8, NGM1 = 384;
         if (IN(pb + 1)) REP(2) { PHASE_IDS();
-            for (int u = bid; u < NCH_OUT * 8; u += G)
+            for (int u = bid; u < NCHUNK * 8; u += G) { const int dir = u & 1, h = (u >> 1) & 3, cid = u >> 3;
+                gla_g1_unit(P, (dir ? wd2b : wd2f) + l * 16 * 512, (dir ? bdb : bdf) + l * 512, DS, DEC, cid, h, dir, lds, tid, lane, wave); }
+            if (G == 256) { if (bid >= 64) for (int u = bid - 64; u < NGM1; u += 192)
+                gmlp_unit_fast(P, CAT, ln_g + l * 1024, ln_b + l * 1024, WSB + (size_t)l * 8 * CH * CH, gbs + l * 8 * CH, u >> 3, u & 7, lds, tid, wave); }
+            else for (int u = bid; u < NGM1; u += G)
                 gmlp_unit_fast(P, CAT, ln_g + l * 1024, ln_b + l * 1024, WSB + (size_t)l * 8 * CH * CH, gbs + l * 8 * CH, u >> 3, u & 7, lds, tid, wave);
-            for (int u = bid; u < NCHUNK * 8; u += G) { const int dir = u & 1, h = (u >> 1) & 3, cid = u >> 3;
-                gla_g1_unit(P, (dir ? wd2b : wd2f) + l * 16 * 512, (dir ? bdb : bdf) + l * 512, DS, DEC, QKG, cid, h, dir, lds, tid, lane, wave); }
         }
         SEAM(pb + 1);
         if (IN(pb + 2)) REP(3) { PHASE_IDS();
@@ -782,7 +809,11 @@
         SEAM(pb + 2);
         if (IN(pb + 3)) REP(4) { PHASE_IDS();
             for (int u = bid; u < NCH_OUT * 4; u += G)
-                gla_g3_unit(P, QKG, SP, out_g + l * 1024, CAT, u >> 2, u & 3, lds, tid, lane, wave);
+                gla_g3_unit(P, wd2f + l * 16 * 512, bdf + l * 512, wd2b + l * 16 * 512, bdb + l * 512, SP, out_g + l * 1024, CAT, u >> 2, u & 3, lds, tid, lane, wave);
+            if (G == 256 && !LAST) { if (bid >= 32) for (int u = NGM1 + bid - 32; u < NGM; u += 224)
+                gmlp_unit_fast(P, CAT, ln_g + l * 1024, ln_b + l * 1024, WSB + (size_t)l * 8 * CH * CH, gbs + l * 8 * CH, u >> 3, u & 7, lds, tid, wave); }
+            else for (int u = NGM1 + bid; u < NGM; u += G)
+                gmlp_unit_fast(P, CAT, ln_g + l * 1024, ln_b + l * 1024, WSB + (size_t)l * 8 * CH * CH, gbs + l * 8 * CH, u >> 3, u & 7, lds, tid, wave);
         }
         SEAM(pb + 3);
         if (IN(pb + 4)) REP(5) { { pg8::Gemm g{CAT, WOUT + (size_t)l * D * D, MX, D, D, D}; pg8::StaticOrder S; S.init(MX, D, G, bid); pg8::EpiProj E{Y, D, 0};
@@ -791,7 +822,8 @@
               pg8::gemm_phase<pg8::EpiPartF32, pg8::SplitOrder, false, true>(lds, g, S, E); } }
         SEAM(pb + 4);
         if (IN(pb + 5)) { PHASE_IDS();
-            RowArgs r{}; r.xin_x = l == 0 ? x : nullptr; r.xin_c = l == 0 ? ctx : nullptr; r.Y = Y; r.YP = LAST ? nullptr : YP; r.X = X; r.H = H; r.modA = modl; r.gA = g_post_mix + l * D; r.gB = g_pre_ffn + l * D; r.mode = 1; r.write_h = 1;
+            RowArgs r{}; r.xin_x = l == 0 ? x : nullptr; r.xin_c = l == 0 ? ctx : nullptr; r.Y = Y; r.YP = LAST ? nullptr : YP; r.X = X; r.Xw = X; r.H = H; r.modA = modl; r.gA = g_post_mix + l * D; r.gB = g_pre_ffn + l * D; r.mode = 1; r.write_h = 1;
+            if ((DUP_MASK >> 8) & 1) { RowArgs d = r; d.Xw = (float*)HID; d.H = (bf16*)(ws + WS_QK); d.out = (float*)HID; row_phase(d, MROWS, lds, tid, lane, gw, ngw); }
             row_phase(r, MROWS, lds, tid, lane, gw, ngw);
         }
         SEAM(pb + 5);
@@ -804,7 +836,8 @@
               pg8::gemm_phase<pg8::EpiPartF32, pg8::SplitOrder, false, true>(lds, g, S, E); } }
         SEAM(pb + 7);
         if (IN(pb + 8)) { PHASE_IDS();
-            RowArgs r{}; r.Y = Y; r.YP = LAST ? nullptr : YP; r.X = X; r.out = a.out; r.H = H; r.modA = modl; r.modB = modl + 5 * NMOD; r.gA = g_post_ffn + l * D; r.gB = g_pre_mix + (l + 1 < NL ? l + 1 : l) * D; r.mode = 2; r.write_h = (l + 1 < NL); r.to_out = (l + 1 == NL);
+            RowArgs r{}; r.Y = Y; r.YP = LAST ? nullptr : YP; r.X = X; r.Xw = X; r.out = a.out; r.H = H; r.modA = modl; r.modB = modl + 5 * NMOD; r.gA = g_post_ffn + l * D; r.gB = g_pre_mix + (l + 1 < NL ? l + 1 : l) * D; r.mode = 2; r.write_h = (l + 1 < NL); r.to_out = (l + 1 == NL);
+            if ((DUP_MASK >> 8) & 1) { RowArgs d = r; d.Xw = (float*)HID; d.H = (bf16*)(ws + WS_QK); d.out = (float*)HID; row_phase(d, MROWS, lds, tid, lane, gw, ngw); }
             row_phase(r, MROWS, lds, tid, lane, gw, ngw);
         }
         SEAM(pb + 8);
@@ -861,7 +894,7 @@
     }
     SEAM(0);
     if (IN(1)) { PHASE_IDS();
-        RowArgs r{}; r.xin_x = x; r.xin_c = ctx; r.X = X; r.H = H; r.modB = MOD; r.gB = g_pre_mix; r.mode = 0; r.write_h = 1;
+        RowArgs r{}; r.xin_x = x; r.xin_c = ctx; r.X = X; r.Xw = X; r.H = H; r.modB = MOD; r.gB = g_pre_mix; r.mode = 0; r.write_h = 1;
         row_phase(r, M, lds, tid, lane, gw, ngw);
     }
     SEAM(1);
```

New measurement: 7.709 ms. Within noise of the previous version (-1.0%).
